# Kernel tuning notes

Hardware: AMD Instinct MI355X
Metric: run time of the kernel (lower is better)

The kernel has to match this reference:

```python
"""One inference step of a hybrid decoder trunk with parallel head groups (Hymba-style).

Each layer reads the residual stream x through ONE combined input projection whose
columns are split between two head groups:
  A) sliding-window grouped-query attention (window 128, 8 query heads, 2 KV heads,
     head_dim 64) with learned per-head attention sinks and ALiBi distance penalties,
     evaluated over banded blocks (each 128-query block reads its own and the previous
     128-key block);
  B) mLSTM matrix memory (4 heads, head_dim 128): causal depthwise conv (width 4) + SiLU
     on the q/k path, headwise q/k maps, exponential input gate, sigmoid forget gate,
     running-max stabiliser, chunkwise-parallel form with per-token causality.
Per-head normalised group outputs are concatenated into ONE output projection, then
DeepNorm post-LN residual, SwiGLU FFN, DeepNorm post-LN residual.
16 learned meta tokens are prepended to prompt sequences; they are preceded by 112
masked padding rows so that they fill their own leading block and the prompt tokens
start exactly on a block boundary.

Inputs:
  x_prompt   (BATCH, SEQ, D_MODEL)
  x_sample   (DEC_BATCH, DEC_SEQ, D_MODEL)
  cache_k, cache_v (DEPTH, DEC_BATCH, WINDOW, N_KV_HEADS, HEAD_DIM): keys/values of the
             last WINDOW positions of each running sequence (oldest first)
  state_conv (DEPTH, DEC_BATCH, CONV_W-1, MLSTM_W): last pre-conv mLSTM q/k-path inputs
  state_C    (DEPTH, DEC_BATCH, M_HEADS, M_HEAD_DIM, M_HEAD_DIM): stabilised C[v, k]
  state_n    (DEPTH, DEC_BATCH, M_HEADS, M_HEAD_DIM): stabilised normaliser
  state_m    (DEPTH, DEC_BATCH, M_HEADS): running-max stabiliser
  weights with a leading DEPTH axis; meta_tokens (N_META, D_MODEL).
Returns the tuple
  (y_prompt (BATCH, SEQ, D_MODEL), y_sample (DEC_BATCH, DEC_SEQ, D_MODEL),
   prompt_k, prompt_v (DEPTH, BATCH, WINDOW, N_KV_HEADS, HEAD_DIM),
   prompt_conv (DEPTH, BATCH, CONV_W-1, MLSTM_W),
   prompt_C (DEPTH, BATCH, M_HEADS, M_HEAD_DIM, M_HEAD_DIM),
   prompt_n (DEPTH, BATCH, M_HEADS, M_HEAD_DIM), prompt_m (DEPTH, BATCH, M_HEADS),
   sample_k, sample_v, sample_conv, sample_C, sample_n, sample_m  -- same layouts with DEC_BATCH)
"""
import jax, jax.numpy as jnp
from jax import lax
import numpy as np

D_MODEL = 1024
BATCH = 4
SEQ = 4096
DEPTH = 1
DEC_BATCH = 128
DEC_SEQ = 8

MIX_W = D_MODEL
ATT_W = MIX_W // 2
MLSTM_W = MIX_W - ATT_W
HEAD_DIM = 64
N_HEADS = ATT_W // HEAD_DIM
N_KV_HEADS = 2
GQA_GROUP = N_HEADS // N_KV_HEADS
KV_W = N_KV_HEADS * HEAD_DIM
WINDOW = 128
BLOCK = WINDOW
M_HEADS = 4
M_HEAD_DIM = MLSTM_W // M_HEADS
CONV_W = 4
N_META = 16
META_PAD = BLOCK - N_META
D_FF = -(-8 * D_MODEL // (3 * 256)) * 256
IN_SPLITS = (ATT_W, KV_W, KV_W, MLSTM_W, MLSTM_W, MLSTM_W, M_HEADS, M_HEADS)
IN_W = sum(IN_SPLITS)
ALIBI_SLOPES = tuple(2.0 ** (-8.0 * (h + 1) / N_HEADS) for h in range(N_HEADS))
DEEPNORM_ALPHA = (2.0 * DEPTH) ** 0.25
DEEPNORM_BETA = (8.0 * DEPTH) ** -0.25
EPS = 1e-5


def layer_norm(x, g, b):
    xf = x.astype(jnp.float32)
    mu = jnp.mean(xf, axis=-1, keepdims=True)
    var = jnp.mean(jnp.square(xf - mu), axis=-1, keepdims=True)
    y = (xf - mu) * lax.rsqrt(var + EPS) * g.astype(jnp.float32) + b.astype(jnp.float32)
    return y.astype(x.dtype)


def head_norm(h, g):
    hf = h.astype(jnp.float32)
    mu = jnp.mean(hf, axis=-1, keepdims=True)
    var = jnp.mean(jnp.square(hf - mu), axis=-1, keepdims=True)
    y = ((hf - mu) * lax.rsqrt(var + EPS)).reshape(h.shape[:-2] + (-1,))
    return (y * g.astype(jnp.float32)).astype(h.dtype)


def split_proj(x, w_in):
    z = x @ w_in
    bounds = np.cumsum(IN_SPLITS)[:-1].tolist()
    return jnp.split(z, bounds, axis=-1)


def causal_conv(ext, w_conv, b_conv):
    l = ext.shape[1] - (CONV_W - 1)
    y = b_conv
    for j in range(CONV_W):
        y = y + ext[:, j:j + l] * w_conv[j]
    return y


def swa_attend(q, k, v, key_valid, sinks):
    f32 = jnp.float32
    lq, lk = q.shape[2], k.shape[2]
    s = jnp.einsum('nbqkgd,nbskd->nbkgqs', q.astype(f32), k.astype(f32)) * (HEAD_DIM ** -0.5)
    dist = WINDOW + jnp.arange(lq)[:, None] - jnp.arange(lk)[None, :]
    band = (dist >= 0) & (dist < WINDOW)
    slopes = jnp.asarray(ALIBI_SLOPES, f32).reshape(N_KV_HEADS, GQA_GROUP)
    alibi = -slopes[:, :, None, None] * dist.astype(f32)
    mask = band[None] & key_valid[:, None, :]
    s = jnp.where(mask[None, :, None, None], s + alibi, -jnp.inf)
    sink = sinks.astype(f32).reshape(N_KV_HEADS, GQA_GROUP)[None, None, :, :, None, None]
    mx = jnp.maximum(jnp.max(s, axis=-1, keepdims=True), sink)
    p = jnp.exp(s - mx)
    p = p / (jnp.sum(p, axis=-1, keepdims=True) + jnp.exp(sink - mx))
    return jnp.einsum('nbkgqs,nbskd->nbqkgd', p, v.astype(f32)).astype(v.dtype)


def mlstm_inputs(c_act, vm, i_pre, f_pre, w_mq, w_mk, b_i, b_f):
    n, l, _ = c_act.shape
    ca = c_act.reshape(n, l, M_HEADS, M_HEAD_DIM)
    q = jnp.einsum('nlhd,hde->nhle', ca, w_mq)
    k = jnp.einsum('nlhd,hde->nhle', ca, w_mk) * (M_HEAD_DIM ** -0.5)
    v = vm.reshape(n, l, M_HEADS, M_HEAD_DIM).transpose(0, 2, 1, 3)
    logi = (i_pre + b_i).astype(jnp.float32).transpose(0, 2, 1)
    logf = jax.nn.log_sigmoid((f_pre + b_f).astype(jnp.float32)).transpose(0, 2, 1)
    return q, k, v, logi, logf


def mlstm_chunk(C_s, n_s, m_s, q, k, v, logi, logf):
    f32 = jnp.float32
    C_s, n_s, m_s = C_s.astype(f32), n_s.astype(f32), m_s.astype(f32)
    q, k, v = q.astype(f32), k.astype(f32), v.astype(f32)
    l = q.shape[-2]
    b = jnp.cumsum(logf, axis=-1)
    causal = jnp.tril(jnp.ones((l, l), bool))
    dmat = jnp.where(causal, b[..., :, None] - b[..., None, :] + logi[..., None, :], -jnp.inf)
    m_inter = b + m_s[..., None]
    m_t = jnp.maximum(m_inter, jnp.max(dmat, axis=-1))
    w_inter = jnp.exp(m_inter - m_t)
    sc = jnp.einsum('nhtk,nhsk->nhts', q, k) * jnp.exp(dmat - m_t[..., None])
    num = w_inter[..., None] * jnp.einsum('nhvk,nhtk->nhtv', C_s, q) + jnp.einsum('nhts,nhsv->nhtv', sc, v)
    den = w_inter * jnp.einsum('nhk,nhtk->nht', n_s, q) + jnp.sum(sc, axis=-1)
    h = num / jnp.maximum(jnp.abs(den), jnp.exp(-m_t))[..., None]
    m_end = m_t[..., -1]
    decay = jnp.exp(b[..., -1] + m_s - m_end)
    wk = jnp.exp(b[..., -1:] - b + logi - m_end[..., None])
    C_new = decay[..., None, None] * C_s + jnp.einsum('nhs,nhsv,nhsk->nhvk', wk, v, k)
    n_new = decay[..., None] * n_s + jnp.einsum('nhs,nhsk->nhk', wk, k)
    return h, (C_new, n_new, m_end)


def mix_and_ffn(x, att, h_m, o_pre, g_attn, g_mlstm, w_out, ln1_g, ln1_b, w_gate, w_up, w_down, ln2_g, ln2_b):
    o = jax.nn.sigmoid(o_pre).reshape(h_m.shape)
    y = jnp.concatenate([head_norm(att, g_attn), head_norm(o * h_m, g_mlstm)], axis=-1)
    x1 = layer_norm(DEEPNORM_ALPHA * x + y @ w_out, ln1_g, ln1_b)
    ffn = (jax.nn.silu(x1 @ w_gate) * (x1 @ w_up)) @ w_down
    return layer_norm(DEEPNORM_ALPHA * x1 + ffn, ln2_g, ln2_b)


def prompt_layer(x, valid, key_valid, w_in, w_conv, b_conv, w_mq, w_mk, b_i, b_f, attn_sinks,
                 g_attn, g_mlstm, w_out, ln1_g, ln1_b, w_gate, w_up, w_down, ln2_g, ln2_b):
    n, p, _ = x.shape
    nb = p // BLOCK
    q, k, v, c, vm, o_pre, i_pre, f_pre = split_proj(x, w_in)
    k = k.reshape(n, p, N_KV_HEADS, HEAD_DIM)
    v = v.reshape(n, p, N_KV_HEADS, HEAD_DIM)

    def band_blocks(t):
        tp = jnp.pad(t, ((0, 0), (BLOCK, 0), (0, 0), (0, 0))).reshape(n, nb + 1, BLOCK, N_KV_HEADS, HEAD_DIM)
        return jnp.concatenate([tp[:, :-1], tp[:, 1:]], axis=2)

    att = swa_attend(q.reshape(n, nb, BLOCK, N_KV_HEADS, GQA_GROUP, HEAD_DIM),
                     band_blocks(k), band_blocks(v), key_valid, attn_sinks).reshape(n, p, N_HEADS, HEAD_DIM)

    c = jnp.where(valid[None, :, None], c, jnp.zeros_like(c))
    c_act = jax.nn.silu(causal_conv(jnp.pad(c, ((0, 0), (CONV_W - 1, 0), (0, 0))), w_conv, b_conv))
    qm, km, vmh, logi, logf = mlstm_inputs(c_act, vm, i_pre, f_pre, w_mq, w_mk, b_i, b_f)
    logi = jnp.where(valid, logi, -jnp.inf)
    logf = jnp.where(valid, logf, 0.0)

    def chunks(t):
        return jnp.moveaxis(t.reshape(t.shape[:2] + (nb, BLOCK) + t.shape[3:]), 2, 0)

    f32 = jnp.float32
    init = (jnp.zeros((n, M_HEADS, M_HEAD_DIM, M_HEAD_DIM), f32),
            jnp.zeros((n, M_HEADS, M_HEAD_DIM), f32),
            jnp.zeros((n, M_HEADS), f32))

    def step(carry, xs):
        h, new = mlstm_chunk(carry[0], carry[1], carry[2], xs[0], xs[1], xs[2], xs[3], xs[4])
        return new, h

    (C_f, n_f, m_f), hs = lax.scan(step, init, (chunks(qm), chunks(km), chunks(vmh), chunks(logi), chunks(logf)))
    h_m = jnp.moveaxis(hs, 0, 2).reshape(n, M_HEADS, p, M_HEAD_DIM).transpose(0, 2, 1, 3).astype(x.dtype)
    y = mix_and_ffn(x, att, h_m, o_pre, g_attn, g_mlstm, w_out, ln1_g, ln1_b, w_gate, w_up, w_down, ln2_g, ln2_b)
    return y, (k[:, -WINDOW:], v[:, -WINDOW:], c[:, -(CONV_W - 1):], C_f, n_f, m_f)


def sample_layer(x, cache_k, cache_v, state_conv, state_C, state_n, state_m, w_in, w_conv, b_conv, w_mq, w_mk,
                 b_i, b_f, attn_sinks, g_attn, g_mlstm, w_out, ln1_g, ln1_b, w_gate, w_up, w_down, ln2_g, ln2_b):
    n, l, _ = x.shape
    q, k, v, c, vm, o_pre, i_pre, f_pre = split_proj(x, w_in)
    k_all = jnp.concatenate([cache_k, k.reshape(n, l, N_KV_HEADS, HEAD_DIM)], axis=1)
    v_all = jnp.concatenate([cache_v, v.reshape(n, l, N_KV_HEADS, HEAD_DIM)], axis=1)
    key_valid = jnp.ones((1, WINDOW + l), bool)
    att = swa_attend(q.reshape(n, 1, l, N_KV_HEADS, GQA_GROUP, HEAD_DIM), k_all[:, None], v_all[:, None],
                     key_valid, attn_sinks).reshape(n, l, N_HEADS, HEAD_DIM)

    ext = jnp.concatenate([state_conv, c], axis=1)
    c_act = jax.nn.silu(causal_conv(ext, w_conv, b_conv))
    qm, km, vmh, logi, logf = mlstm_inputs(c_act, vm, i_pre, f_pre, w_mq, w_mk, b_i, b_f)
    h, (C_f, n_f, m_f) = mlstm_chunk(state_C, state_n, state_m, qm, km, vmh, logi, logf)
    h_m = h.transpose(0, 2, 1, 3).astype(x.dtype)
    y = mix_and_ffn(x, att, h_m, o_pre, g_attn, g_mlstm, w_out, ln1_g, ln1_b, w_gate, w_up, w_down, ln2_g, ln2_b)
    return y, (k_all[:, -WINDOW:], v_all[:, -WINDOW:], ext[:, -(CONV_W - 1):], C_f, n_f, m_f)


def setup_inputs(seed: int = 0) -> dict:
    key = jax.random.key(seed)
    ks = jax.random.split(key, 32)
    f32 = jnp.float32

    def nrm(k, shape, scale):
        return jax.random.normal(k, shape, f32) * scale

    return {
        'x_prompt': nrm(ks[0], (BATCH, SEQ, D_MODEL), 1.0),
        'x_sample': nrm(ks[1], (DEC_BATCH, DEC_SEQ, D_MODEL), 1.0),
        'cache_k': nrm(ks[2], (DEPTH, DEC_BATCH, WINDOW, N_KV_HEADS, HEAD_DIM), 1.0),
        'cache_v': nrm(ks[3], (DEPTH, DEC_BATCH, WINDOW, N_KV_HEADS, HEAD_DIM), 1.0),
        'state_conv': nrm(ks[4], (DEPTH, DEC_BATCH, CONV_W - 1, MLSTM_W), 1.0),
        'state_C': nrm(ks[5], (DEPTH, DEC_BATCH, M_HEADS, M_HEAD_DIM, M_HEAD_DIM), 0.1),
        'state_n': nrm(ks[6], (DEPTH, DEC_BATCH, M_HEADS, M_HEAD_DIM), 0.1),
        'state_m': nrm(ks[7], (DEPTH, DEC_BATCH, M_HEADS), 1.0),
        'meta_tokens': nrm(ks[8], (N_META, D_MODEL), 1.0),
        'w_in': nrm(ks[9], (DEPTH, D_MODEL, IN_W), D_MODEL ** -0.5),
        'w_conv': nrm(ks[10], (DEPTH, CONV_W, MLSTM_W), CONV_W ** -0.5),
        'b_conv': nrm(ks[11], (DEPTH, MLSTM_W), 0.02),
        'w_mq': nrm(ks[12], (DEPTH, M_HEADS, M_HEAD_DIM, M_HEAD_DIM), M_HEAD_DIM ** -0.5),
        'w_mk': nrm(ks[13], (DEPTH, M_HEADS, M_HEAD_DIM, M_HEAD_DIM), M_HEAD_DIM ** -0.5),
        'b_i': nrm(ks[14], (DEPTH, M_HEADS), 0.1),
        'b_f': jnp.broadcast_to(jnp.linspace(3.0, 6.0, M_HEADS, dtype=f32), (DEPTH, M_HEADS)) + nrm(ks[15], (DEPTH, M_HEADS), 0.01),
        'attn_sinks': nrm(ks[16], (DEPTH, N_HEADS), 0.5),
        'g_attn': 1.0 + nrm(ks[17], (DEPTH, ATT_W), 0.02),
        'g_mlstm': 1.0 + nrm(ks[18], (DEPTH, MLSTM_W), 0.02),
        'w_out': nrm(ks[19], (DEPTH, MIX_W, D_MODEL), MIX_W ** -0.5 * DEEPNORM_BETA),
        'ln1_g': 1.0 + nrm(ks[20], (DEPTH, D_MODEL), 0.02),
        'ln1_b': nrm(ks[21], (DEPTH, D_MODEL), 0.02),
        'w_gate': nrm(ks[22], (DEPTH, D_MODEL, D_FF), D_MODEL ** -0.5),
        'w_up': nrm(ks[23], (DEPTH, D_MODEL, D_FF), D_MODEL ** -0.5),
        'w_down': nrm(ks[24], (DEPTH, D_FF, D_MODEL), D_FF ** -0.5 * DEEPNORM_BETA),
        'ln2_g': 1.0 + nrm(ks[25], (DEPTH, D_MODEL), 0.02),
        'ln2_b': nrm(ks[26], (DEPTH, D_MODEL), 0.02),
    }


def reference(x_prompt, x_sample, cache_k, cache_v, state_conv, state_C, state_n, state_m, meta_tokens,
              w_in, w_conv, b_conv, w_mq, w_mk, b_i, b_f, attn_sinks, g_attn, g_mlstm, w_out,
              ln1_g, ln1_b, w_gate, w_up, w_down, ln2_g, ln2_b):
    b, s, d = x_prompt.shape
    p = s + BLOCK
    meta = jnp.broadcast_to(meta_tokens[None].astype(x_prompt.dtype), (b, N_META, d))
    xp = jnp.concatenate([jnp.zeros((b, META_PAD, d), x_prompt.dtype), meta, x_prompt], axis=1)
    valid = jnp.arange(p) >= META_PAD
    nb = p // BLOCK
    key_pos = (jnp.arange(nb)[:, None] - 1) * BLOCK + jnp.arange(2 * BLOCK)[None, :]
    key_valid = key_pos >= META_PAD
    xs = x_sample
    p_states, s_states = [], []
    for layer in range(DEPTH):
        lw = (w_in[layer], w_conv[layer], b_conv[layer], w_mq[layer], w_mk[layer], b_i[layer], b_f[layer],
              attn_sinks[layer], g_attn[layer], g_mlstm[layer], w_out[layer], ln1_g[layer], ln1_b[layer],
              w_gate[layer], w_up[layer], w_down[layer], ln2_g[layer], ln2_b[layer])
        xp, ps = prompt_layer(xp, valid, key_valid, *lw)
        xs, ss = sample_layer(xs, cache_k[layer], cache_v[layer], state_conv[layer], state_C[layer],
                              state_n[layer], state_m[layer], *lw)
        p_states.append(ps)
        s_states.append(ss)
    pk, pv, pconv, pC, pn, pm = [jnp.stack(t) for t in zip(*p_states)]
    sk, sv, sconv, sC, sn, sm = [jnp.stack(t) for t in zip(*s_states)]
    y_prompt = xp[:, BLOCK:]
    return (y_prompt, xs, pk, pv, pconv, pC, pn, pm, sk, sv, sconv, sC, sn, sm)
```

## Files before the change

kernel.hip:

```cpp
#include <hip/hip_runtime.h>
#include <hip/hip_cooperative_groups.h>
#include <cstdio>
#include <cstdint>
namespace cg = cooperative_groups;
namespace pg8 {
#define PG8_LAS __attribute__((address_space(3)))
typedef unsigned short bf16_t;
typedef short bf16x8 __attribute__((ext_vector_type(8)));
typedef float f32x4 __attribute__((ext_vector_type(4)));
typedef unsigned u32x4 __attribute__((ext_vector_type(4)));
constexpr int BM = 256, BK = 64, HALF = 128, HTB = HALF * BK * 2  , STAGE_BYTES = 8 * HTB, NXCD = 8, WGM = 8;

__host__ __device__ __forceinline__ int lds_byte(int r, int c) { const int st = (r >> 4) * 2 + (c >> 5), rr = r & 15, cc = c & 31, ob = rr * 64 + cc * 2; return st * 1024 + (ob ^ (((ob >> 9) & 1) << 5)); }
__host__ __device__ __forceinline__ void stage_rc(int b, int& R, int& C) { const int st = b / 1024, sb = b % 1024, swz = sb ^ (((sb >> 9) & 1) << 5); R = (st >> 1) * 16 + swz / 64; C = (st & 1) * 32 + (swz % 64) / 2; }
__host__ __device__ __forceinline__ int perm32(int rho) { const int n = rho >> 4, i = rho & 15; return 8 * (i >> 2) + 4 * n + (i & 3); }

struct Unit { int pm, pn, koff, nt; };
struct Gemm { const bf16_t* A; const bf16_t* Bt; int M, N, K; };

struct StaticOrder {
    int nM, nN, nwg, G, c, ntf;
    __host__ __device__ void init(int M, int N, int G_, int c_, int K_ = 1024) { nM = M / BM; nN = N / BM; nwg = nM * nN; G = G_; c = c_; ntf = K_ / BK; }
    __host__ __device__ bool next(int i, Unit& u) const {
        const long L = (long)i * G + c; if (L >= nwg) return false;
        map((int)L, u); return true;
    }
    __host__ __device__ void map(int wgid, Unit& u) const {
        { const int q = nwg / NXCD, r = nwg % NXCD, xcd = wgid % NXCD, off = wgid / NXCD; wgid = (xcd < r ? xcd * (q + 1) : r * (q + 1) + (xcd - r) * q) + off; }
        const int nig = WGM * nN, gid = wgid / nig, fm = gid * WGM, gsz = (nM - fm) < WGM ? (nM - fm) : WGM;
        u.pm = fm + ((wgid % nig) % gsz); u.pn = (wgid % nig) / gsz; u.koff = 0; u.nt = ntf;
    }
    __device__ __forceinline__ void a_ready(const Unit&) const {}
    __device__ __forceinline__ void done(const Unit&) const {}
};

__device__ __forceinline__ unsigned cvt_pk_bf16(float lo, float hi) { unsigned r; asm volatile("v_cvt_pk_bf16_f32 %0, %1, %2" : "=v"(r) : "v"(lo), "v"(hi)); return r; }
typedef float f32x2 __attribute__((ext_vector_type(2)));
template <int S> struct TailOrder {
    StaticOrder so; int ntf;
    __host__ __device__ void init(int N, int G_, int c_, int K_) { so.init(16384, N, G_, c_, K_); ntf = K_ / BK; }
    __host__ __device__ bool next(int i, Unit& u) const {
        const long L = (long)i * so.G + so.c;
        if (L >= so.nwg + 16 * S) return false;
        const bool tail = L >= so.nwg;
        Unit a; so.map(tail ? 0 : (int)L, a);
        const int q = tail ? (int)(L - so.nwg) : 0, tile = q / S, sp = q - tile * S;
        u.pm = tail ? 64 + (tile >> 2) : a.pm; u.pn = tail ? (tile & 3) : a.pn; u.nt = tail ? ntf / S : ntf; u.koff = tail ? sp * (ntf / S) * BK : 0; return true;
    }
    __device__ __forceinline__ void a_ready(const Unit&) const {}
    __device__ __forceinline__ void done(const Unit&) const {}
};
struct EpiStoreBf16 {
    static constexpr bool PERM = true, AFTER_DRAIN = false;
    bf16_t* O; int ldc;
    __device__ __forceinline__ void operator()(const f32x4 (&acc)[2][2][4][2], const Unit& u, int wr, int wc, int fr, int fq) const {
        const int row0 = u.pm * BM + wr * 64 + fr, col0 = u.pn * BM + wc * 32 + 8 * fq;
#pragma unroll
        for (int ai = 0; ai < 2; ++ai)
#pragma unroll
            for (int m = 0; m < 4; ++m) { bf16_t* rowp = O + (size_t)(row0 + ai * HALF + m * 16) * ldc + col0;
#pragma unroll
                for (int bj = 0; bj < 2; ++bj) { const f32x4 v0 = acc[ai][bj][m][0], v1 = acc[ai][bj][m][1];
                    u32x4 w; w.x = cvt_pk_bf16(v0[0], v0[1]); w.y = cvt_pk_bf16(v0[2], v0[3]); w.z = cvt_pk_bf16(v1[0], v1[1]); w.w = cvt_pk_bf16(v1[2], v1[3]);
                    *(u32x4*)(rowp + bj * HALF) = w; } }
    }
};
__device__ __forceinline__ float silu_f(float g) { return g * __builtin_amdgcn_rcpf(1.0f + __expf(-g)); }
struct EpiSwiGLU {
    static constexpr bool PERM = true, AFTER_DRAIN = false;
    bf16_t* H; int ldh;
    __device__ __forceinline__ void operator()(const f32x4 (&acc)[2][2][4][2], const Unit& u, int wr, int wc, int fr, int fq) const {
        const int row0 = u.pm * BM + wr * 64 + fr, col0 = u.pn * HALF + wc * 32 + 8 * fq;
#pragma unroll
        for (int ai = 0; ai < 2; ++ai)
#pragma unroll
            for (int m = 0; m < 4; ++m) { bf16_t* rowp = H + (size_t)(row0 + ai * HALF + m * 16) * ldh + col0;
                const f32x4 g0 = acc[ai][0][m][0], g1 = acc[ai][0][m][1], u0 = acc[ai][1][m][0], u1 = acc[ai][1][m][1];
                u32x4 w; w.x = cvt_pk_bf16(silu_f(g0[0]) * u0[0], silu_f(g0[1]) * u0[1]); w.y = cvt_pk_bf16(silu_f(g0[2]) * u0[2], silu_f(g0[3]) * u0[3]);
                w.z = cvt_pk_bf16(silu_f(g1[0]) * u1[0], silu_f(g1[1]) * u1[1]); w.w = cvt_pk_bf16(silu_f(g1[2]) * u1[2], silu_f(g1[3]) * u1[3]);
                *(u32x4*)rowp = w; }
    }
};
template <bool BASE_BF16, int NS0, int KPER, long OFF0, long OFF1>
struct EpiResSlab {
    static constexpr bool PERM = false, AFTER_DRAIN = false;
    const void* base; bf16_t* out; float* wsf;
    __device__ __forceinline__ void operator()(const f32x4 (&acc)[2][2][4][2], const Unit& u, int wr, int wc, int fr, int fq) const {
        typedef unsigned u32x2v __attribute__((ext_vector_type(2)));
        constexpr int ld = 1024; constexpr float alpha = 1.189207115002721f;
        const int col0 = u.pn * BM + wc * 32 + 4 * fq;
        if (u.pm < 64) {
            const size_t t0 = (size_t)(u.pm * BM) * ld;
            f32x4 t[2][2][4][2];
#pragma unroll
            for (int ai = 0; ai < 2; ++ai)
#pragma unroll
                for (int m = 0; m < 4; ++m) { const int r = ai * HALF + wr * 64 + m * 16 + fr;
#pragma unroll
                    for (int bj = 0; bj < 2; ++bj)
#pragma unroll
                        for (int n = 0; n < 2; ++n) { const size_t o = t0 + (size_t)r * ld + col0 + bj * HALF + n * 16; f32x4 bv;
                            if (BASE_BF16) { const u32x2v w = *(const u32x2v*)((const bf16_t*)base + o); bv = (f32x4){__uint_as_float(w.x << 16), __uint_as_float(w.x & 0xffff0000u), __uint_as_float(w.y << 16), __uint_as_float(w.y & 0xffff0000u)}; }
                            else bv = *(const f32x4*)((const float*)base + o);
                            t[ai][bj][m][n] = bv * alpha + acc[ai][bj][m][n]; } }
            asm volatile("s_waitcnt vmcnt(0)" ::: "memory");
#pragma unroll
            for (int ai = 0; ai < 2; ++ai)
#pragma unroll
                for (int m = 0; m < 4; ++m) { const int r = ai * HALF + wr * 64 + m * 16 + fr;
#pragma unroll
                    for (int bj = 0; bj < 2; ++bj)
#pragma unroll
                        for (int n = 0; n < 2; ++n) { const size_t o = t0 + (size_t)r * ld + col0 + bj * HALF + n * 16;
                            u32x2v ow; ow.x = cvt_pk_bf16(t[ai][bj][m][n][0], t[ai][bj][m][n][1]); ow.y = cvt_pk_bf16(t[ai][bj][m][n][2], t[ai][bj][m][n][3]); *(u32x2v*)(out + o) = ow; } }
        } else {
            const int sp = u.koff / KPER;
            float* ot = wsf + (sp < NS0 ? OFF0 + (long)sp * 1048576 : OFF1 + (long)(sp - NS0) * 1048576) + (long)((u.pm - 64) * BM) * ld;
#pragma unroll
            for (int ai = 0; ai < 2; ++ai)
#pragma unroll
                for (int m = 0; m < 4; ++m) { const int r = ai * HALF + wr * 64 + m * 16 + fr;
#pragma unroll
                    for (int bj = 0; bj < 2; ++bj)
#pragma unroll
                        for (int n = 0; n < 2; ++n) *(f32x4*)(ot + (size_t)r * ld + col0 + bj * HALF + n * 16) = acc[ai][bj][m][n]; }
        }
    }
};
template <class Epi, class Sched, bool ALIGN_EPI = false, bool SP2 = false, bool VARK = false>
__device__ __forceinline__ void gemm_phase(PG8_LAS unsigned char* lds, const Gemm g, const Sched S, const Epi E) {
    int tid_ = threadIdx.x; asm volatile("" : "+v"(tid_));
    const int tid = tid_, wid = __builtin_amdgcn_readfirstlane(tid >> 6), lane = tid & 63, wr = wid >> 2, wc = wid & 3, fr = lane & 15, fq = lane >> 4;
    const int K = g.K;
    unsigned voffA[2], voffB[2];
#pragma unroll
    for (int i = 0; i < 2; ++i) { int R, C; stage_rc(tid * 16 + i * 8192, R, C); const int Rb = Epi::PERM ? ((R & ~31) + perm32(R & 31)) : R;
        voffA[i] = (unsigned)(R * K + C) * 2u; voffB[i] = (unsigned)(Rb * K + C) * 2u; }
    const size_t kstep = (size_t)(BK * 2);
    const size_t hstep = (size_t)HALF * K * 2;
    const size_t tstep = 2 * hstep;
    const unsigned ldsw = (unsigned)wid * 1024u;
    const int aoff = lds_byte(wr * 64 + fr, fq * 8), boff = lds_byte(wc * 32 + fr, fq * 8);
#define PG8_SA(b, h) (((b) * 2 + (h)) * HTB)
#define PG8_SB(b, h) ((4 + (b) * 2 + (h)) * HTB)
#define PG8_STAGE(bufoff, gbase, voff) do { _Pragma("unroll") for (int _i = 0; _i < 2; ++_i) \
        __builtin_amdgcn_global_load_lds((const unsigned*)((const char*)(gbase) + (voff)[_i]), (PG8_LAS unsigned*)(lds + (bufoff) + ldsw + _i * 8192), 16, 0, 0); } while (0)
#define PG8_LDA(dst, b, h) do { _Pragma("unroll") for (int m = 0; m < 4; ++m) _Pragma("unroll") for (int k = 0; k < 2; ++k) dst[m][k] = *(const PG8_LAS bf16x8*)(lds + PG8_SA(b, h) + aoff + m * 2048 + k * 1024); } while (0)
#define PG8_LDB(dst, b, h) do { _Pragma("unroll") for (int n = 0; n < 2; ++n) _Pragma("unroll") for (int k = 0; k < 2; ++k) dst[n][k] = *(const PG8_LAS bf16x8*)(lds + PG8_SB(b, h) + boff + n * 2048 + k * 1024); } while (0)
#define PG8_MMA(ai, bj, At, Bt) do { __builtin_amdgcn_s_setprio(1); _Pragma("unroll") for (int m = 0; m < 4; ++m) _Pragma("unroll") for (int n = 0; n < 2; ++n) _Pragma("unroll") for (int k = 0; k < 2; ++k) \
        acc[ai][bj][m][n] = __builtin_amdgcn_mfma_f32_16x16x32_bf16(Bt[n][k], At[m][k], acc[ai][bj][m][n], 0, 0, 0); __builtin_amdgcn_s_setprio(0); } while (0)
#define PG8_WAIT_V(n) asm volatile("s_waitcnt vmcnt(" #n ")" ::: "memory")
#define PG8_WAIT_L(n) asm volatile("s_waitcnt lgkmcnt(" #n ")" ::: "memory")
#define PG8_BAR __builtin_amdgcn_s_barrier()
#define PG8_SCHED __builtin_amdgcn_sched_barrier(0)
    Unit cur, nxt; int ui = 0;
    if (!S.next(0, cur)) return;
    f32x4 acc[2][2][4][2];
#pragma unroll
    for (int a = 0; a < 2; ++a)
#pragma unroll
        for (int b = 0; b < 2; ++b)
#pragma unroll
            for (int m = 0; m < 4; ++m)
#pragma unroll
                for (int n = 0; n < 2; ++n) acc[a][b][m][n] = (f32x4){0.f, 0.f, 0.f, 0.f};
    bf16x8 At[4][2], B0[2][2], B1[2][2];
    const char* cA = (const char*)g.A + (size_t)cur.pm * tstep + (VARK ? (size_t)cur.koff * 2 : 0); const char* cB = (const char*)g.Bt + (size_t)cur.pn * tstep + (VARK ? (size_t)cur.koff * 2 : 0);
    S.a_ready(cur);
    if constexpr (SP2) {
        PG8_STAGE(PG8_SB(0, 0), cB, voffB); PG8_STAGE(PG8_SB(0, 1), cB + hstep, voffB); PG8_STAGE(PG8_SA(0, 0), cA, voffA); PG8_STAGE(PG8_SA(0, 1), cA + hstep, voffA);
        if (wr == 1) PG8_BAR;
        PG8_WAIT_V(2); PG8_BAR;
        PG8_STAGE(PG8_SB(1, 0), cB + kstep, voffB); PG8_STAGE(PG8_SA(1, 0), cA + kstep, voffA); PG8_STAGE(PG8_SB(1, 1), cB + hstep + kstep, voffB);
        PG8_WAIT_V(6); PG8_BAR;
    } else {
        PG8_STAGE(PG8_SB(0, 0), cB, voffB); PG8_STAGE(PG8_SA(0, 0), cA, voffA); PG8_STAGE(PG8_SB(0, 1), cB + hstep, voffB); PG8_STAGE(PG8_SA(0, 1), cA + hstep, voffA);
        if (wr == 1) PG8_BAR;
        PG8_WAIT_V(4); PG8_BAR;
        PG8_STAGE(PG8_SB(1, 0), cB + kstep, voffB); PG8_STAGE(PG8_SA(1, 0), cA + kstep, voffA); PG8_STAGE(PG8_SB(1, 1), cB + hstep + kstep, voffB);
        PG8_WAIT_V(6); PG8_BAR;
    }
    for (;;) {
        const bool has_next = S.next(ui + 1, nxt);
        const char* nA = has_next ? (const char*)g.A + (size_t)nxt.pm * tstep + (VARK ? (size_t)nxt.koff * 2 : 0) : cA; const char* nB = has_next ? (const char*)g.Bt + (size_t)nxt.pn * tstep + (VARK ? (size_t)nxt.koff * 2 : 0) : cB;
        const int nt = VARK ? cur.nt : K / BK;
        for (int t = 0; t < nt; t += 2) {
            const bool last = (t == nt - 2);
            const char* a1 = cA + (size_t)(t + 1) * kstep;
            const char* a2 = last ? nA : cA + (size_t)(t + 2) * kstep; const char* b2 = last ? nB : cB + (size_t)(t + 2) * kstep;
            const char* a3 = a2 + kstep; const char* b3 = b2 + kstep;
            if (last && has_next) S.a_ready(nxt);
            if constexpr (SP2) {
            PG8_LDB(B0, 0, 0); PG8_LDB(B1, 0, 1); PG8_SCHED; PG8_LDA(At, 0, 0); PG8_STAGE(PG8_SA(1, 1), a1 + hstep, voffA);
            PG8_WAIT_V(8); PG8_WAIT_L(0); PG8_BAR; PG8_MMA(0, 0, At, B0); PG8_MMA(0, 1, At, B1); PG8_BAR; PG8_SCHED;
            PG8_LDA(At, 0, 1); PG8_STAGE(PG8_SB(0, 0), b2, voffB); PG8_STAGE(PG8_SB(0, 1), b2 + hstep, voffB); PG8_STAGE(PG8_SA(0, 0), a2, voffA);
            PG8_WAIT_V(8); PG8_WAIT_L(0); PG8_BAR; PG8_MMA(1, 0, At, B0); PG8_MMA(1, 1, At, B1); PG8_BAR; PG8_SCHED;
            PG8_LDB(B0, 1, 0); PG8_LDB(B1, 1, 1); PG8_SCHED; PG8_LDA(At, 1, 0); PG8_STAGE(PG8_SA(0, 1), a2 + hstep, voffA);
            PG8_WAIT_V(8); PG8_WAIT_L(0); PG8_BAR; PG8_MMA(0, 0, At, B0); PG8_MMA(0, 1, At, B1); PG8_BAR; PG8_SCHED;
            PG8_LDA(At, 1, 1); PG8_STAGE(PG8_SB(1, 0), b3, voffB); PG8_STAGE(PG8_SB(1, 1), b3 + hstep, voffB); PG8_STAGE(PG8_SA(1, 0), a3, voffA);
            PG8_WAIT_V(8); PG8_WAIT_L(0); PG8_BAR; PG8_MMA(1, 0, At, B0); PG8_MMA(1, 1, At, B1); PG8_BAR; PG8_SCHED;
            } else {
            PG8_LDB(B0, 0, 0); PG8_SCHED; PG8_LDA(At, 0, 0); PG8_STAGE(PG8_SA(1, 1), a1 + hstep, voffA);
            PG8_WAIT_L(8); PG8_BAR; PG8_WAIT_L(0); PG8_MMA(0, 0, At, B0); PG8_BAR; PG8_SCHED;
            PG8_LDB(B1, 0, 1); PG8_STAGE(PG8_SB(0, 0), b2, voffB);
            PG8_BAR; PG8_WAIT_L(0); PG8_MMA(0, 1, At, B1); PG8_BAR;
            PG8_LDA(At, 0, 1); PG8_STAGE(PG8_SA(0, 0), a2, voffA);
            PG8_BAR; PG8_WAIT_L(0); PG8_MMA(1, 0, At, B0); PG8_BAR; PG8_SCHED;
            PG8_STAGE(PG8_SB(0, 1), b2 + hstep, voffB);
            PG8_WAIT_V(6); PG8_BAR; PG8_MMA(1, 1, At, B1); PG8_BAR;
            PG8_LDB(B0, 1, 0); PG8_SCHED; PG8_LDA(At, 1, 0); PG8_STAGE(PG8_SA(0, 1), a2 + hstep, voffA);
            PG8_WAIT_L(8); PG8_BAR; PG8_WAIT_L(0); PG8_MMA(0, 0, At, B0); PG8_BAR; PG8_SCHED;
            PG8_LDB(B1, 1, 1); PG8_STAGE(PG8_SB(1, 0), b3, voffB);
            PG8_BAR; PG8_WAIT_L(0); PG8_MMA(0, 1, At, B1); PG8_BAR;
            PG8_LDA(At, 1, 1); PG8_STAGE(PG8_SA(1, 0), a3, voffA);
            PG8_BAR; PG8_WAIT_L(0); PG8_MMA(1, 0, At, B0); PG8_BAR; PG8_SCHED;
            PG8_STAGE(PG8_SB(1, 1), b3 + hstep, voffB);
            PG8_WAIT_V(6); PG8_BAR; PG8_MMA(1, 1, At, B1); PG8_BAR;
            }
        }
        if constexpr (ALIGN_EPI) { if (wr == 0) PG8_BAR; }
        if constexpr (!Epi::AFTER_DRAIN) { E(acc, cur, wr, wc, fr, fq); S.done(cur); }
        if (!has_next) break;
#pragma unroll
        for (int a = 0; a < 2; ++a)
#pragma unroll
            for (int b = 0; b < 2; ++b)
#pragma unroll
                for (int m = 0; m < 4; ++m)
#pragma unroll
                    for (int n = 0; n < 2; ++n) acc[a][b][m][n] = (f32x4){0.f, 0.f, 0.f, 0.f};
        cur = nxt; cA = nA; cB = nB; ++ui;
        if constexpr (ALIGN_EPI) { if (wr == 1) PG8_BAR; }
    }
    PG8_WAIT_V(0);
    if constexpr (!ALIGN_EPI) { if (wr == 0) PG8_BAR; }
    PG8_BAR;
    if constexpr (Epi::AFTER_DRAIN) { E.fused(acc, cur, wr, wc, fr, fq, lds, wid, lane); S.done(cur); }
#undef PG8_SA
#undef PG8_SB
#undef PG8_STAGE
#undef PG8_LDA
#undef PG8_LDB
#undef PG8_MMA
#undef PG8_WAIT_V
#undef PG8_WAIT_L
#undef PG8_BAR
#undef PG8_SCHED
}
}

#define LAS __attribute__((address_space(3)))
typedef unsigned short bf16;
typedef unsigned v4u __attribute__((ext_vector_type(4)));
typedef unsigned v2u __attribute__((ext_vector_type(2)));
typedef float f32x4 __attribute__((ext_vector_type(4)));
typedef float f32x2 __attribute__((ext_vector_type(2)));
typedef short bf16x8 __attribute__((ext_vector_type(8)));
#define MFMA16(a, b, c) __builtin_amdgcn_mfma_f32_16x16x32_bf16((a), (b), (c), 0, 0, 0)
#define LDS_WAIT() asm volatile("s_waitcnt lgkmcnt(0)" ::: "memory")

constexpr int NTHR = 512;
constexpr int MROWS = 17920, MMAIN = 17408, R_SAMPLE = 16384, R_BLK0 = 17408;
constexpr int ZW = 2304, INW = 2312, DFF = 2816;
constexpr int ZC_K = 512, ZC_V = 640, ZC_C = 768, ZC_VM = 1280, ZC_O = 1792;
constexpr float ALPHA = 1.189207115002721f, LN_EPS = 1e-5f, KSCALE = 0.08838834764831845f;
enum { I_XP = 0, I_XS, I_CK, I_CV, I_SCONV, I_SC, I_SN, I_SM, I_META, I_WIN, I_WCONV, I_BCONV, I_WMQ, I_WMK, I_BI, I_BF, I_SINK, I_GATT, I_GML, I_WOUT, I_LN1G, I_LN1B, I_WGATE, I_WUP, I_WDOWN, I_LN2G, I_LN2B };
constexpr size_t O_YP = 0, O_YS = 16777216, O_PK = O_YS + 1048576, O_PV = O_PK + 65536, O_PCONV = O_PV + 65536, O_PC = O_PCONV + 6144, O_PN = O_PC + 262144, O_PM = O_PN + 2048,
                 O_SK = O_PM + 16, O_SV = O_SK + 2097152, O_SCONV = O_SV + 2097152, O_SC = O_SCONV + 196608, O_SN = O_SC + 8388608, O_SM = O_SN + 65536, O_END = O_SM + 512;
static_assert(O_END == 31072784, "output size");
constexpr size_t MiB = 1u << 20;
constexpr size_t WS_WIN = 1 * MiB, WS_WOUT = 6 * MiB, WS_WGU = 8 * MiB, WS_WDN = 19 * MiB, WS_WMQ = 25 * MiB, WS_WMK = 25 * MiB + 131072;
constexpr size_t WS_GATES = 26 * MiB, WS_SCAL = 27 * MiB, WS_CSUM = 27 * MiB + 32768, WS_DN = 27 * MiB + 65536, WS_NS = 27 * MiB + 524288;
constexpr size_t WS_XB = 29 * MiB, WS_DC = 29 * MiB, WS_Z = 64 * MiB, WS_QM = 143 * MiB, WS_KM = 143 * MiB + (size_t)MROWS * 512 * 2, WS_CS = 178 * MiB, WS_Y = 195 * MiB;
constexpr size_t WS_T1 = 29 * MiB, WS_X1B = 97 * MiB, WS_H = 131 * MiB, WS_X1S = 229 * MiB  , WS_SLABB = 233 * MiB  , WS_SLABA = 29 * MiB  , WS_T2B = 61 * MiB  , WS_TOKG = 249 * MiB  , WS_END = 251 * MiB;
static_assert(WS_KM + (size_t)MROWS * 512 * 2 <= WS_CS && WS_Z + (size_t)MROWS * ZW * 2 <= WS_QM && WS_H + (size_t)MMAIN * DFF * 2 <= WS_END && WS_T1 + (size_t)MMAIN * 4096 <= WS_X1B, "ws map");
constexpr int LDS_BYTES = 132096;

struct Params { const float* in[27]; float* out; unsigned char* ws; int ph_lo, ph_hi; };

__device__ __forceinline__ int row_of(int b, int pos) { return pos >= 128 ? b * 4096 + (pos - 128) : R_BLK0 + b * 128 + pos; }
__device__ __forceinline__ float bflo(unsigned w) { return __uint_as_float(w << 16); }
__device__ __forceinline__ float bfhi(unsigned w) { return __uint_as_float(w & 0xffff0000u); }
__device__ __forceinline__ float bf2f(unsigned short h) { return __uint_as_float(((unsigned)h) << 16); }
__device__ __forceinline__ unsigned pk2(float lo, float hi) { return pg8::cvt_pk_bf16(lo, hi); }
__device__ __forceinline__ unsigned short f2bf1(float x) { return (unsigned short)(pg8::cvt_pk_bf16(x, 0.f) & 0xffffu); }
__device__ __forceinline__ float wave_sum(float v) {
#pragma unroll
    for (int o = 1; o < 64; o <<= 1) v += __shfl_xor(v, o);
    return v;
}
__device__ __forceinline__ float quad_sum(float v) { v += __shfl_xor(v, 16); v += __shfl_xor(v, 32); return v; }
__device__ __forceinline__ float quad_max(float v) { v = fmaxf(v, __shfl_xor(v, 16)); v = fmaxf(v, __shfl_xor(v, 32)); return v; }
__device__ __forceinline__ float sigmoid_f(float x) { return 1.0f / (1.0f + __expf(-x)); }
__device__ __forceinline__ float logsig_f(float x) { return fminf(x, 0.f) - __logf(1.0f + __expf(-fabsf(x))); }
__device__ __forceinline__ void unpack8(const v4u r, float (&x)[8]) { x[0] = bflo(r.x); x[1] = bfhi(r.x); x[2] = bflo(r.y); x[3] = bfhi(r.y); x[4] = bflo(r.z); x[5] = bfhi(r.z); x[6] = bflo(r.w); x[7] = bfhi(r.w); }
__device__ __forceinline__ unsigned elem16(const v4u r, int e) { const unsigned w = (e >> 1) == 0 ? r.x : (e >> 1) == 1 ? r.y : (e >> 1) == 2 ? r.z : r.w; return (e & 1) ? (w >> 16) : (w & 0xffffu); }
__device__ __forceinline__ void store_vt(LAS bf16* VT, int stride, int c0, int s0, const v4u (&raw)[4]) {
#pragma unroll
    for (int e = 0; e < 8; ++e) { v2u o; o.x = elem16(raw[0], e) | (elem16(raw[1], e) << 16); o.y = elem16(raw[2], e) | (elem16(raw[3], e) << 16);
        *(LAS v2u*)(VT + (c0 + e) * stride + s0) = o; }
}
__device__ __forceinline__ bf16x8 mk8(const v2u lo, const v2u hi) { v4u t; t.x = lo.x; t.y = lo.y; t.z = hi.x; t.w = hi.y; return __builtin_bit_cast(bf16x8, t); }
__device__ __forceinline__ bf16x8 pack8(const float (&p)[8]) { v4u t; t.x = pk2(p[0], p[1]); t.y = pk2(p[2], p[3]); t.z = pk2(p[4], p[5]); t.w = pk2(p[6], p[7]); return __builtin_bit_cast(bf16x8, t); }

__device__ __forceinline__ void tr_item(const float* W, int ldw, int k0, int n0, bf16* WT, int drow0, int ldk, LAS float* scr, int lane) {
#pragma unroll
    for (int i = 0; i < 8; ++i) { const int kk = 8 * i + (lane >> 3), c4 = lane & 7; const f32x4 v = *(const f32x4*)(W + (size_t)(k0 + kk) * ldw + n0 + 4 * c4);
        LAS float* d = scr + kk * 33 + 4 * c4; d[0] = v[0]; d[1] = v[1]; d[2] = v[2]; d[3] = v[3]; }
    LDS_WAIT();
    const int c = lane & 7;
#pragma unroll
    for (int j = 0; j < 4; ++j) { const int n = (lane >> 3) + 8 * j; const LAS float* s = scr + (8 * c) * 33 + n;
        v4u o; o.x = pk2(s[0 * 33], s[1 * 33]); o.y = pk2(s[2 * 33], s[3 * 33]); o.z = pk2(s[4 * 33], s[5 * 33]); o.w = pk2(s[6 * 33], s[7 * 33]);
        *(v4u*)(WT + (size_t)(drow0 + n) * ldk + k0 + 8 * c) = o; }
    LDS_WAIT();
}
__device__ __forceinline__ void scan_vals(const float (&li)[2], const float (&lf)[2], int lane, float (&bb)[2], float (&aa)[2], float (&mx)[2]) {
    const float s = lf[0] + lf[1]; float sc = s;
#pragma unroll
    for (int o = 1; o < 64; o <<= 1) { const float n = __shfl_up(sc, o); if (lane >= o) sc += n; }
    const float excl = sc - s;
    bb[0] = excl + lf[0]; bb[1] = bb[0] + lf[1];
    aa[0] = li[0] - bb[0]; aa[1] = li[1] - bb[1];
    float pc = fmaxf(aa[0], aa[1]);
#pragma unroll
    for (int o = 1; o < 64; o <<= 1) { const float n = __shfl_up(pc, o); if (lane >= o) pc = fmaxf(pc, n); }
    float exm = __shfl_up(pc, 1); if (lane == 0) exm = -INFINITY;
    mx[0] = fmaxf(exm, aa[0]); mx[1] = fmaxf(mx[0], aa[1]);
}
__device__ __forceinline__ void p0_load_row(const Params& p, int R, int lane, f32x4 (&v)[4]) {
    const float* src = nullptr;
    if (R < R_SAMPLE) src = p.in[I_XP] + (size_t)R * 1024;
    else if (R < R_BLK0) src = p.in[I_XS] + (size_t)(R - R_SAMPLE) * 1024;
    else { const int pp = (R - R_BLK0) & 127; if (pp >= 112) src = p.in[I_META] + (size_t)(pp - 112) * 1024; }
    if (src) {
#pragma unroll
        for (int j = 0; j < 4; ++j) v[j] = ((const f32x4*)src)[lane + 64 * j];
    } else {
#pragma unroll
        for (int j = 0; j < 4; ++j) v[j] = (f32x4){0.f, 0.f, 0.f, 0.f};
    }
}
__device__ __forceinline__ void p0_prologue(const Params& p, LAS unsigned char* lds, int tid) {
    const int lane = tid & 63, wave = __builtin_amdgcn_readfirstlane(tid >> 6);
    LAS float* scr = (LAS float*)(lds + wave * 16384);
    unsigned char* ws = p.ws;
    const int gw = (int)blockIdx.x * 8 + wave, NGW = (int)gridDim.x * 8;
    {
        f32x4 wa[4][4], wb[4][4];
        {
            LAS float* wl = (LAS float*)lds;
            for (int k = tid; k < 1024; k += NTHR) { const float* wp = p.in[I_WIN] + (size_t)k * INW + ZW; *(LAS f32x4*)(wl + k * 8) = *(const f32x4*)wp; *(LAS f32x4*)(wl + k * 8 + 4) = *(const f32x4*)(wp + 4); }
            __syncthreads();
#pragma unroll
            for (int j = 0; j < 4; ++j)
#pragma unroll
                for (int e = 0; e < 4; ++e) { const LAS float* wp = wl + (4 * lane + 256 * j + e) * 8; wa[j][e] = *(const LAS f32x4*)wp; wb[j][e] = *(const LAS f32x4*)(wp + 4); }
            __syncthreads();
        }
        bf16* Xb = (bf16*)(ws + WS_XB); float* gates = (float*)(ws + WS_GATES);
        f32x4 v[4];
        int R = gw; if (R < MROWS) p0_load_row(p, R, lane, v);
        while (R < MROWS) {
            const int Rn = R + NGW; f32x4 vn[4];
            if (Rn < MROWS) p0_load_row(p, Rn, lane, vn);
            f32x4 ga = {0.f, 0.f, 0.f, 0.f}, gb = {0.f, 0.f, 0.f, 0.f};
            unsigned long long* o8 = (unsigned long long*)(Xb + (size_t)R * 1024) + lane;
#pragma unroll
            for (int j = 0; j < 4; ++j) {
                o8[64 * j] = (unsigned long long)pk2(v[j][0], v[j][1]) | ((unsigned long long)pk2(v[j][2], v[j][3]) << 32);
#pragma unroll
                for (int e = 0; e < 4; ++e) { ga += wa[j][e] * v[j][e]; gb += wb[j][e] * v[j][e]; }
            }
#pragma unroll
            for (int e = 0; e < 4; ++e) { ga[e] = wave_sum(ga[e]); gb[e] = wave_sum(gb[e]); }
            if (lane == 0) { *(f32x4*)(gates + (size_t)R * 8) = ga; *(f32x4*)(gates + (size_t)R * 8 + 4) = gb; }
#pragma unroll
            for (int j = 0; j < 4; ++j) v[j] = vn[j];
            R = Rn;
        }
    }
    constexpr int I_IN = 16 * 72, I_OUT = 16 * 32, I_G = 16 * 88, I_D = 44 * 32, I_M = 32;
    constexpr int NIT = I_IN + I_OUT + 2 * I_G + I_D + 2 * I_M;
    for (int it = gw; it < NIT; it += NGW) {
        int r = it;
        if (r < I_IN) { const int kb = r / 72, nb = r % 72; tr_item(p.in[I_WIN], INW, 64 * kb, 32 * nb, (bf16*)(ws + WS_WIN), 32 * nb, 1024, scr, lane); continue; } r -= I_IN;
        if (r < I_OUT) { const int kb = r / 32, nb = r % 32; tr_item(p.in[I_WOUT], 1024, 64 * kb, 32 * nb, (bf16*)(ws + WS_WOUT), 32 * nb, 1024, scr, lane); continue; } r -= I_OUT;
        if (r < I_G) { const int kb = r / 88, nb = r % 88, n0 = 32 * nb; tr_item(p.in[I_WGATE], DFF, 64 * kb, n0, (bf16*)(ws + WS_WGU), (n0 >> 7) * 256 + (n0 & 127), 1024, scr, lane); continue; } r -= I_G;
        if (r < I_G) { const int kb = r / 88, nb = r % 88, n0 = 32 * nb; tr_item(p.in[I_WUP], DFF, 64 * kb, n0, (bf16*)(ws + WS_WGU), (n0 >> 7) * 256 + 128 + (n0 & 127), 1024, scr, lane); continue; } r -= I_G;
        if (r < I_D) { const int kb = r / 32, nb = r % 32; tr_item(p.in[I_WDOWN], 1024, 64 * kb, 32 * nb, (bf16*)(ws + WS_WDN), 32 * nb, DFF, scr, lane); continue; } r -= I_D;
        if (r < I_M) { const int h = r >> 3, kb = (r >> 2) & 1, nb = r & 3; tr_item(p.in[I_WMQ] + h * 16384, 128, 64 * kb, 32 * nb, (bf16*)(ws + WS_WMQ) + h * 16384, 32 * nb, 128, scr, lane); continue; } r -= I_M;
        { const int h = r >> 3, kb = (r >> 2) & 1, nb = r & 3; tr_item(p.in[I_WMK] + h * 16384, 128, 64 * kb, 32 * nb, (bf16*)(ws + WS_WMK) + h * 16384, 32 * nb, 128, scr, lane); }
    }
}

__device__ __forceinline__ void chunk_scan(const float* gates, const float* b_i, const float* b_f, int b, int j, int h, int lane, float (&bb)[2], float (&aa)[2], float (&mx)[2]) {
    const int R0 = row_of(b, 128 * j);
    float li[2], lf[2];
#pragma unroll
    for (int i = 0; i < 2; ++i) { const int t = 2 * lane + i, pos = 128 * j + t; const float* g = gates + (size_t)(R0 + t) * 8;
        const float ip = g[h] + b_i[h], fp = g[4 + h] + b_f[h]; const bool valid = pos >= 112;
        li[i] = valid ? ip : -INFINITY; lf[i] = valid ? logsig_f(fp) : 0.f; }
    scan_vals(li, lf, lane, bb, aa, mx);
}

template <bool SAMPLE>
__device__ __forceinline__ void unit_mlstm_a(const Params& p, LAS unsigned char* lds, int tid, int b, int j, int h) {
    const int lane = tid & 63, wave = __builtin_amdgcn_readfirstlane(tid >> 6);
    LAS bf16* CA = (LAS bf16*)lds; LAS bf16* VT = (LAS bf16*)(lds + 34816); LAS bf16* KT = (LAS bf16*)(lds + 69632);
    LAS float* wk = (LAS float*)(lds + 104448); LAS float* sB = wk + 128; LAS float* sM = sB + 64;
    unsigned char* ws = p.ws;
    const bf16* Z = (const bf16*)(ws + WS_Z); const float* gates = (const float*)(ws + WS_GATES);
    const int u = SAMPLE ? 0 : (b * 33 + j) * 4 + h, R0 = SAMPLE ? R_SAMPLE + 128 * b : row_of(b, 128 * j);
    {
        const int rg = tid >> 4, c8 = tid & 15, col = 128 * h + 8 * c8;
        float wc[4][8], bc[8];
#pragma unroll
        for (int jj = 0; jj < 4; ++jj) { const f32x4 a0 = *(const f32x4*)(p.in[I_WCONV] + jj * 512 + col), a1 = *(const f32x4*)(p.in[I_WCONV] + jj * 512 + col + 4);
            wc[jj][0] = a0[0]; wc[jj][1] = a0[1]; wc[jj][2] = a0[2]; wc[jj][3] = a0[3]; wc[jj][4] = a1[0]; wc[jj][5] = a1[1]; wc[jj][6] = a1[2]; wc[jj][7] = a1[3]; }
        { const f32x4 a0 = *(const f32x4*)(p.in[I_BCONV] + col), a1 = *(const f32x4*)(p.in[I_BCONV] + col + 4);
            bc[0] = a0[0]; bc[1] = a0[1]; bc[2] = a0[2]; bc[3] = a0[3]; bc[4] = a1[0]; bc[5] = a1[1]; bc[6] = a1[2]; bc[7] = a1[3]; }
        float x[7][8];
#pragma unroll
        for (int i = 0; i < 7; ++i) { const int lt = 4 * rg + i - 3; v4u raw = {0u, 0u, 0u, 0u};
            if (SAMPLE) {
                if (i >= 3 || (rg & 1)) { raw = *(const v4u*)(Z + (size_t)(R0 + lt) * ZW + ZC_C + col); unpack8(raw, x[i]); }
                else { const float* sp = p.in[I_SCONV] + (size_t)((16 * b + (rg >> 1)) * 3 + i) * 512 + col; const f32x4 a0 = *(const f32x4*)sp, a1 = *(const f32x4*)(sp + 4);
                    x[i][0] = a0[0]; x[i][1] = a0[1]; x[i][2] = a0[2]; x[i][3] = a0[3]; x[i][4] = a1[0]; x[i][5] = a1[1]; x[i][6] = a1[2]; x[i][7] = a1[3]; }
            } else {
                if (lt >= 0) raw = *(const v4u*)(Z + (size_t)(R0 + lt) * ZW + ZC_C + col);
                else if (j > 0) raw = *(const v4u*)(Z + (size_t)row_of(b, 128 * j + lt) * ZW + ZC_C + col);
                unpack8(raw, x[i]); } }
#pragma unroll
        for (int r = 0; r < 4; ++r) { float y[8];
#pragma unroll
            for (int e = 0; e < 8; ++e) { const float t = bc[e] + wc[0][e] * x[r][e] + wc[1][e] * x[r + 1][e] + wc[2][e] * x[r + 2][e] + wc[3][e] * x[r + 3][e]; y[e] = t * sigmoid_f(t); }
            v4u o; o.x = pk2(y[0], y[1]); o.y = pk2(y[2], y[3]); o.z = pk2(y[4], y[5]); o.w = pk2(y[6], y[7]);
            *(LAS v4u*)(CA + (4 * rg + r) * 136 + 8 * c8) = o; }
        if (!SAMPLE) { v4u raw[4];
#pragma unroll
            for (int r = 0; r < 4; ++r) raw[r] = *(const v4u*)(Z + (size_t)(R0 + 4 * rg + r) * ZW + ZC_VM + col);
            store_vt(VT, 136, 8 * c8, 4 * rg, raw); }
    }
    if (!SAMPLE && wave == 0) {
        float bb[2], aa[2], mx[2]; chunk_scan(gates, p.in[I_BI], p.in[I_BF], b, j, h, lane, bb, aa, mx);
        const float Bc = __shfl(bb[1], 63), Ml = __shfl(mx[1], 63), Mref = (Ml == -INFINITY) ? 0.f : Ml;
        wk[2 * lane] = __expf(aa[0] - Mref); wk[2 * lane + 1] = __expf(aa[1] - Mref);
        float* tg = (float*)(ws + WS_TOKG) + ((size_t)(R0 + 2 * lane) * 4 + h) * 4;
        *(f32x4*)tg = (f32x4){aa[0], bb[0], mx[0], 0.f}; *(f32x4*)(tg + 16) = (f32x4){aa[1], bb[1], mx[1], 0.f};
        if (lane == 0) *(f32x2*)((float*)(ws + WS_CSUM) + 2 * u) = (f32x2){Bc, Ml};
    }
    __syncthreads();
    const int wr = wave >> 1, wcn = wave & 1, fr = lane & 15, fq = lane >> 4;
    {
        f32x4 aq[2][4], ak[2][4];
#pragma unroll
        for (int mi = 0; mi < 2; ++mi)
#pragma unroll
            for (int ni = 0; ni < 4; ++ni) { aq[mi][ni] = (f32x4){0.f, 0.f, 0.f, 0.f}; ak[mi][ni] = (f32x4){0.f, 0.f, 0.f, 0.f}; }
        const bf16* Wq = (const bf16*)(ws + WS_WMQ) + h * 16384; const bf16* Wk = (const bf16*)(ws + WS_WMK) + h * 16384;
#pragma unroll
        for (int kk = 0; kk < 4; ++kk) { bf16x8 a[2];
#pragma unroll
            for (int mi = 0; mi < 2; ++mi) a[mi] = *(const LAS bf16x8*)(CA + (32 * wr + 16 * mi + fr) * 136 + 32 * kk + 8 * fq);
#pragma unroll
            for (int ni = 0; ni < 4; ++ni) { const int off = (64 * wcn + 16 * ni + fr) * 128 + 32 * kk + 8 * fq;
                const bf16x8 bq = *(const bf16x8*)(Wq + off), bk = *(const bf16x8*)(Wk + off);
#pragma unroll
                for (int mi = 0; mi < 2; ++mi) { aq[mi][ni] = MFMA16(a[mi], bq, aq[mi][ni]); ak[mi][ni] = MFMA16(a[mi], bk, ak[mi][ni]); } } }
        bf16* QM = (bf16*)(ws + WS_QM); bf16* KM = (bf16*)(ws + WS_KM);
#pragma unroll
        for (int mi = 0; mi < 2; ++mi)
#pragma unroll
            for (int ni = 0; ni < 4; ++ni) { const int col = 64 * wcn + 16 * ni + fr, rowb = 32 * wr + 16 * mi + 4 * fq; float kw[4];
#pragma unroll
                for (int r = 0; r < 4; ++r) { const int row = rowb + r; const size_t o = (size_t)(R0 + row) * 512 + 128 * h + col;
                    QM[o] = f2bf1(aq[mi][ni][r]); const float kv = ak[mi][ni][r] * KSCALE; KM[o] = f2bf1(kv); kw[r] = SAMPLE ? 0.f : kv * wk[row]; }
                if (!SAMPLE) { v2u o2; o2.x = pk2(kw[0], kw[1]); o2.y = pk2(kw[2], kw[3]); *(LAS v2u*)(KT + col * 136 + rowb) = o2; } }
    }
    __syncthreads();
    if (!SAMPLE) {
        f32x4 dc[2][4];
#pragma unroll
        for (int mi = 0; mi < 2; ++mi)
#pragma unroll
            for (int ni = 0; ni < 4; ++ni) dc[mi][ni] = (f32x4){0.f, 0.f, 0.f, 0.f};
#pragma unroll
        for (int kk = 0; kk < 4; ++kk) { bf16x8 a[2], bfr[4];
#pragma unroll
            for (int mi = 0; mi < 2; ++mi) a[mi] = *(const LAS bf16x8*)(VT + (32 * wr + 16 * mi + fr) * 136 + 32 * kk + 8 * fq);
#pragma unroll
            for (int ni = 0; ni < 4; ++ni) bfr[ni] = *(const LAS bf16x8*)(KT + (64 * wcn + 16 * ni + fr) * 136 + 32 * kk + 8 * fq);
#pragma unroll
            for (int mi = 0; mi < 2; ++mi)
#pragma unroll
                for (int ni = 0; ni < 4; ++ni) dc[mi][ni] = MFMA16(a[mi], bfr[ni], dc[mi][ni]); }
        float* DCu = (float*)(ws + WS_DC) + (size_t)u * 16384;
#pragma unroll
        for (int mi = 0; mi < 2; ++mi)
#pragma unroll
            for (int ni = 0; ni < 4; ++ni)
#pragma unroll
                for (int r = 0; r < 4; ++r) DCu[(32 * wr + 16 * mi + 4 * fq + r) * 128 + 64 * wcn + 16 * ni + fr] = dc[mi][ni][r];
        if (tid < 128) { float s = 0.f;
            for (int ss = 0; ss < 128; ss += 2) { const unsigned w = *(const LAS unsigned*)(KT + tid * 136 + ss); s += bflo(w) + bfhi(w); }
            ((float*)(ws + WS_DN))[u * 128 + tid] = s; }
    }
    __syncthreads();
}

__device__ __forceinline__ void attn_core(const LAS bf16* Ks, int ksd, const LAS bf16* VT, int vsd, int p0, int qi, int smin, const bf16x8 (&Qf)[2], float slope, float sink,
                                          const float* g_attn_h, bf16* yrow, bool store, int fr, int fq) {
    f32x4 gat[4];
#pragma unroll
    for (int dt = 0; dt < 4; ++dt) gat[dt] = *(const f32x4*)(g_attn_h + 16 * dt + 4 * fq);
    float sc[5][8]; float mxv = -INFINITY;
#pragma unroll
    for (int pi = 0; pi < 5; ++pi) { const int pp = p0 + pi; f32x4 s0 = {0.f, 0.f, 0.f, 0.f}, s1 = {0.f, 0.f, 0.f, 0.f};
#pragma unroll
        for (int kk = 0; kk < 2; ++kk) { const bf16x8 a0 = *(const LAS bf16x8*)(Ks + (32 * pp + fr) * ksd + 32 * kk + 8 * fq), a1 = *(const LAS bf16x8*)(Ks + (32 * pp + 16 + fr) * ksd + 32 * kk + 8 * fq);
            s0 = MFMA16(a0, Qf[kk], s0); s1 = MFMA16(a1, Qf[kk], s1); }
#pragma unroll
        for (int r = 0; r < 4; ++r) {
            { const int s = 32 * pp + 4 * fq + r, dist = 128 + qi - s; const bool ok = dist >= 0 && dist < 128 && s >= smin; const float v = ok ? s0[r] * 0.125f - slope * (float)dist : -INFINITY; sc[pi][r] = v; mxv = fmaxf(mxv, v); }
            { const int s = 32 * pp + 16 + 4 * fq + r, dist = 128 + qi - s; const bool ok = dist >= 0 && dist < 128 && s >= smin; const float v = ok ? s1[r] * 0.125f - slope * (float)dist : -INFINITY; sc[pi][4 + r] = v; mxv = fmaxf(mxv, v); }
        } }
    mxv = fmaxf(quad_max(mxv), sink);
    float psum = 0.f; f32x4 o[4];
#pragma unroll
    for (int dt = 0; dt < 4; ++dt) o[dt] = (f32x4){0.f, 0.f, 0.f, 0.f};
#pragma unroll
    for (int pi = 0; pi < 5; ++pi) { const int pp = p0 + pi; float pv[8];
#pragma unroll
        for (int i = 0; i < 8; ++i) { pv[i] = __expf(sc[pi][i] - mxv); psum += pv[i]; }
        const bf16x8 Pf = pack8(pv);
#pragma unroll
        for (int dt = 0; dt < 4; ++dt) { const LAS bf16* vp = VT + (16 * dt + fr) * vsd + 32 * pp + 4 * fq;
            o[dt] = MFMA16(mk8(*(const LAS v2u*)vp, *(const LAS v2u*)(vp + 16)), Pf, o[dt]); } }
    psum = quad_sum(psum);
    const float inv = 1.0f / (psum + __expf(sink - mxv));
    float sum = 0.f;
#pragma unroll
    for (int dt = 0; dt < 4; ++dt) { o[dt] = o[dt] * inv; sum += (o[dt][0] + o[dt][1]) + (o[dt][2] + o[dt][3]); }
    const float mean = quad_sum(sum) * (1.0f / 64.0f); float q = 0.f;
#pragma unroll
    for (int dt = 0; dt < 4; ++dt) { o[dt] = o[dt] - mean; q += (o[dt][0] * o[dt][0] + o[dt][1] * o[dt][1]) + (o[dt][2] * o[dt][2] + o[dt][3] * o[dt][3]); }
    const float rstd = 1.0f / sqrtf(quad_sum(q) * (1.0f / 64.0f) + LN_EPS);
    if (store) {
#pragma unroll
        for (int dt = 0; dt < 4; ++dt) o[dt] = o[dt] * rstd * gat[dt];
#pragma unroll
        for (int dt = 0; dt < 4; ++dt) { const int d0 = 16 * dt + 4 * fq; v2u w; w.x = pk2(o[dt][0], o[dt][1]); w.y = pk2(o[dt][2], o[dt][3]); *(v2u*)(yrow + d0) = w; }
    }
}
__device__ __forceinline__ void unit_attn_prompt(const Params& p, LAS unsigned char* lds, int tid, int b, int blk, int head) {
    const int lane = tid & 63, wave = __builtin_amdgcn_readfirstlane(tid >> 6), fr = lane & 15, fq = lane >> 4, kvh = head >> 2;
    LAS bf16* Ks = (LAS bf16*)lds; LAS bf16* VT = (LAS bf16*)(lds + 36864);
    const bf16* Z = (const bf16*)(p.ws + WS_Z);
    { const int key = tid >> 1, half = tid & 1, R = row_of(b, 128 * (blk - 1) + key);
#pragma unroll
      for (int i = 0; i < 4; ++i) *(LAS v4u*)(Ks + key * 72 + 32 * half + 8 * i) = *(const v4u*)(Z + (size_t)R * ZW + ZC_K + 64 * kvh + 32 * half + 8 * i); }
    { const int kg = tid >> 3, dg = tid & 7; v4u raw[4];
#pragma unroll
      for (int r = 0; r < 4; ++r) raw[r] = *(const v4u*)(Z + (size_t)row_of(b, 128 * (blk - 1) + 4 * kg + r) * ZW + ZC_V + 64 * kvh + 8 * dg);
      store_vt(VT, 264, 8 * dg, 4 * kg, raw); }
    const int qi = 16 * wave + fr, Rq = b * 4096 + 128 * (blk - 1) + qi;
    bf16x8 Qf[2];
#pragma unroll
    for (int kk = 0; kk < 2; ++kk) Qf[kk] = *(const bf16x8*)(Z + (size_t)Rq * ZW + 64 * head + 32 * kk + 8 * fq);
    __syncthreads();
    attn_core(Ks, 72, VT, 264, wave >> 1, qi, 112 - 128 * (blk - 1), Qf, exp2f(-(float)(head + 1)), p.in[I_SINK][head], p.in[I_GATT] + 64 * head,
              (bf16*)(p.ws + WS_Y) + (size_t)Rq * 1024 + 64 * head, true, fr, fq);
    __syncthreads();
}
__device__ __forceinline__ void unit_attn_sample(const Params& p, LAS unsigned char* lds, int tid, int n) {
    const int lane = tid & 63, wave = __builtin_amdgcn_readfirstlane(tid >> 6), fr = lane & 15, fq = lane >> 4, head = wave, kvh = head >> 2;
    LAS bf16* Ks = (LAS bf16*)lds; LAS bf16* VT = (LAS bf16*)(lds + 46080);
    const bf16* Z = (const bf16*)(p.ws + WS_Z);
    for (int t = tid; t < 2560; t += NTHR) { const int c = t & 7, key = (t >> 3) % 160, kv = t / 1280; v4u o = {0u, 0u, 0u, 0u};
        if (key < 128) { const float* s = p.in[I_CK] + ((size_t)(n * 128 + key) * 2 + kv) * 64 + 8 * c; const f32x4 a = *(const f32x4*)s, bq = *(const f32x4*)(s + 4);
            o.x = pk2(a[0], a[1]); o.y = pk2(a[2], a[3]); o.z = pk2(bq[0], bq[1]); o.w = pk2(bq[2], bq[3]); }
        else if (key < 136) o = *(const v4u*)(Z + (size_t)(R_SAMPLE + 8 * n + key - 128) * ZW + ZC_K + 64 * kv + 8 * c);
        *(LAS v4u*)(Ks + (kv * 160 + key) * 72 + 8 * c) = o; }
    for (int t = tid; t < 640; t += NTHR) { const int dg = t & 7, kg = (t >> 3) % 40, kv = t / 320; v4u raw[4];
#pragma unroll
        for (int r = 0; r < 4; ++r) { const int key = 4 * kg + r; v4u o = {0u, 0u, 0u, 0u};
            if (key < 128) { const float* s = p.in[I_CV] + ((size_t)(n * 128 + key) * 2 + kv) * 64 + 8 * dg; const f32x4 a = *(const f32x4*)s, bq = *(const f32x4*)(s + 4);
                o.x = pk2(a[0], a[1]); o.y = pk2(a[2], a[3]); o.z = pk2(bq[0], bq[1]); o.w = pk2(bq[2], bq[3]); }
            else if (key < 136) o = *(const v4u*)(Z + (size_t)(R_SAMPLE + 8 * n + key - 128) * ZW + ZC_V + 64 * kv + 8 * dg);
            raw[r] = o; }
        store_vt(VT + kv * 64 * 168, 168, 8 * dg, 4 * kg, raw); }
    __syncthreads();
    const int qi = fr, Rq = R_SAMPLE + 8 * n + (fr & 7);
    bf16x8 Qf[2];
#pragma unroll
    for (int kk = 0; kk < 2; ++kk) { v4u q = *(const v4u*)(Z + (size_t)Rq * ZW + 64 * head + 32 * kk + 8 * fq); if (fr >= 8) q = (v4u){0u, 0u, 0u, 0u}; Qf[kk] = __builtin_bit_cast(bf16x8, q); }
    attn_core(Ks + kvh * 160 * 72, 72, VT + kvh * 64 * 168, 168, 0, qi, 0, Qf, exp2f(-(float)(head + 1)), p.in[I_SINK][head], p.in[I_GATT] + 64 * head,
              (bf16*)(p.ws + WS_Y) + (size_t)Rq * 1024 + 64 * head, fr < 8, fr, fq);
    __syncthreads();
}

__device__ __forceinline__ void unit_mlstm_sample(const Params& p, LAS unsigned char* lds, int tid, int n0, int h) {
    const int lane = tid & 63, wave = __builtin_amdgcn_readfirstlane(tid >> 6);
    constexpr int PST = 5504;
#define SB_PTRS(pp) LAS float* ca = (LAS float*)lds + (pp) * PST; LAS float* qs = ca + 1024; LAS float* ks = qs + 1024; LAS float* vs = ks + 1024; LAS float* hs = vs + 1024; LAS float* sm = hs + 1024; \
    LAS float* s_li = sm, *s_lf = sm + 8, *s_ga = sm + 16, *s_mu = sm + 24, *s_wi = sm + 32, *s_mt = sm + 40, *s_wk = sm + 48, *s_nq = sm + 56, *s_Sd = sm + 64, *s_sc = sm + 128, *s_raw = sm + 136; \
    (void)ca; (void)qs; (void)ks; (void)vs; (void)hs; (void)s_li; (void)s_lf; (void)s_ga; (void)s_mu; (void)s_wi; (void)s_mt; (void)s_wk; (void)s_nq; (void)s_Sd; (void)s_sc; (void)s_raw;
    const bf16* Z = (const bf16*)(p.ws + WS_Z); const float* gates = (const float*)(p.ws + WS_GATES);
    const int vv = tid >> 2, part = tid & 3;
    float C[2][32]; float og0[2], og1[2];
#pragma unroll
    for (int pp = 0; pp < 2; ++pp) { const int n = n0 + 64 * pp, nh = n * 4 + h, R0 = R_SAMPLE + 8 * n;
        const float* cp = p.in[I_SC] + ((size_t)nh * 128 + vv) * 128 + 32 * part;
#pragma unroll
        for (int i = 0; i < 8; ++i) { const f32x4 c4 = *(const f32x4*)(cp + 4 * i); C[pp][4 * i] = c4[0]; C[pp][4 * i + 1] = c4[1]; C[pp][4 * i + 2] = c4[2]; C[pp][4 * i + 3] = c4[3]; }
        og0[pp] = bf2f(Z[(size_t)(R0 + 2 * part) * ZW + ZC_O + 128 * h + vv]); og1[pp] = bf2f(Z[(size_t)(R0 + 2 * part + 1) * ZW + ZC_O + 128 * h + vv]); }
#pragma unroll
    for (int pp = 0; pp < 2; ++pp) { SB_PTRS(pp) const int n = n0 + 64 * pp, nh = n * 4 + h, R0 = R_SAMPLE + 8 * n;
        const int l = tid >> 6, cc = tid & 63; const size_t o = (size_t)(R0 + l) * 512 + 128 * h + 2 * cc;
        const unsigned qw = *(const unsigned*)((const bf16*)(p.ws + WS_QM) + o), kw = *(const unsigned*)((const bf16*)(p.ws + WS_KM) + o);
        const unsigned vw = *(const unsigned*)(Z + (size_t)(R0 + l) * ZW + ZC_VM + 128 * h + 2 * cc);
        qs[l * 128 + 2 * cc] = bflo(qw); qs[l * 128 + 2 * cc + 1] = bfhi(qw); ks[l * 128 + 2 * cc] = bflo(kw); ks[l * 128 + 2 * cc + 1] = bfhi(kw);
        vs[l * 128 + 2 * cc] = bflo(vw); vs[l * 128 + 2 * cc + 1] = bfhi(vw);
        if (tid < 128) ca[tid] = p.in[I_SN][(size_t)nh * 128 + tid];
        if (tid < 8) { const float* g = gates + (size_t)(R0 + tid) * 8; s_li[tid] = g[h] + p.in[I_BI][h]; s_lf[tid] = logsig_f(g[4 + h] + p.in[I_BF][h]); }
    }
    __syncthreads();
    if (tid < 16) {
        const int pp = tid >> 3, l8 = tid & 7; SB_PTRS(pp) const int nh = (n0 + 64 * pp) * 4 + h;
        const float m_s = p.in[I_SM][nh]; float bsum = 0.f, mxr = -INFINITY, a = 0.f;
        for (int l = 0; l <= l8; ++l) { bsum += s_lf[l]; a = s_li[l] - bsum; mxr = fmaxf(mxr, a); }
        const float mu = fmaxf(m_s, mxr), mu_last = __shfl(mu, 8 * pp + 7), mt = bsum + mu;
        s_ga[l8] = a; s_mu[l8] = mu; s_wi[l8] = __expf(m_s - mu); s_mt[l8] = mt; s_wk[l8] = __expf(a - mu_last);
        if (l8 == 7) { s_sc[0] = __expf(m_s - mu_last); p.out[O_SM + nh] = mt; }
    }
    if (tid >= 64 && tid < 64 + 288) {
        const int id2 = (tid - 64) >> 1, pq = tid & 1, pp = id2 >= 72 ? 1 : 0, id = id2 - 72 * pp; SB_PTRS(pp)
        const LAS float* ap = qs + (id < 64 ? (id >> 3) : (id - 64)) * 128 + 64 * pq; const LAS float* bp = (id < 64 ? ks + (id & 7) * 128 : ca) + 64 * pq;
        float dot = 0.f;
#pragma unroll
        for (int k = 0; k < 64; ++k) dot += ap[k] * bp[k];
        dot += __shfl_xor(dot, 1);
        if (pq == 0) s_raw[id] = dot; }
    __syncthreads();
    if (tid < 144) { const int pp = tid >= 72 ? 1 : 0, r = tid - 72 * pp; SB_PTRS(pp)
        if (r < 64) { const int t = r >> 3, s2 = r & 7; s_Sd[r] = (s2 <= t) ? s_raw[r] * __expf(s_ga[s2] - s_mu[t]) : 0.f; }
        else s_nq[r - 64] = s_raw[r]; }
    __syncthreads();
#pragma unroll
    for (int pp = 0; pp < 2; ++pp) { SB_PTRS(pp) const int nh = (n0 + 64 * pp) * 4 + h; const float decay = s_sc[0];
#pragma unroll
        for (int t = 0; t < 8; ++t) { float s = 0.f;
#pragma unroll
            for (int k = 0; k < 32; ++k) s += C[pp][k] * qs[t * 128 + 32 * part + k];
            s += __shfl_xor(s, 1); s += __shfl_xor(s, 2);
            if ((t >> 1) == part) { float num = s_wi[t] * s, den = s_wi[t] * s_nq[t];
#pragma unroll
                for (int s2 = 0; s2 < 8; ++s2) { const float w = s_Sd[t * 8 + s2]; num += w * vs[s2 * 128 + vv]; den += w; }
                const float hval = num / fmaxf(fabsf(den), __expf(-s_mt[t]));
                hs[t * 128 + vv] = sigmoid_f((t & 1) ? og1[pp] : og0[pp]) * hval; } }
        float wv[8];
#pragma unroll
        for (int s2 = 0; s2 < 8; ++s2) wv[s2] = s_wk[s2] * vs[s2 * 128 + vv];
        float* op = p.out + O_SC + ((size_t)nh * 128 + vv) * 128 + 32 * part;
#pragma unroll
        for (int i = 0; i < 8; ++i) { f32x4 o4;
#pragma unroll
            for (int e = 0; e < 4; ++e) { float acc = decay * C[pp][4 * i + e];
#pragma unroll
                for (int s2 = 0; s2 < 8; ++s2) acc += wv[s2] * ks[s2 * 128 + 32 * part + 4 * i + e];
                o4[e] = acc; }
            *(f32x4*)(op + 4 * i) = o4; }
        if (tid < 128) { float acc = decay * ca[tid];
#pragma unroll
            for (int s2 = 0; s2 < 8; ++s2) acc += s_wk[s2] * ks[s2 * 128 + tid];
            p.out[O_SN + (size_t)nh * 128 + tid] = acc; }
    }
    __syncthreads();
#pragma unroll
    for (int pp = 0; pp < 2; ++pp) { SB_PTRS(pp) const int R0 = R_SAMPLE + 8 * (n0 + 64 * pp);
        const int t = wave; const float v0 = hs[t * 128 + 2 * lane], v1 = hs[t * 128 + 2 * lane + 1];
        const float mean = wave_sum(v0 + v1) * (1.0f / 128.0f); const float d0 = v0 - mean, d1 = v1 - mean;
        const float rstd = 1.0f / sqrtf(wave_sum(d0 * d0 + d1 * d1) * (1.0f / 128.0f) + LN_EPS);
        const float* g = p.in[I_GML] + 128 * h + 2 * lane;
        *(unsigned*)((bf16*)(p.ws + WS_Y) + (size_t)(R0 + t) * 1024 + 512 + 128 * h + 2 * lane) = pk2(d0 * rstd * g[0], d1 * rstd * g[1]);
    }
    __syncthreads();
#undef SB_PTRS
}

__device__ __forceinline__ void p2_copies(const Params& p, int tid) {
    const bf16* Z = (const bf16*)(p.ws + WS_Z); float* out = p.out;
    const int gt = blockIdx.x * NTHR + tid, GS = gridDim.x * NTHR;
    constexpr int NA = 2 * 128 * 3840;
    for (int i0 = gt; i0 < NA; i0 += 4 * GS) { f32x4 v[4]; size_t dst[4];
#pragma unroll
        for (int k = 0; k < 4; ++k) { const int i = i0 + k * GS; if (i < NA) { const int which = i >= NA / 2, r = i - which * (NA / 2), n = r / 3840, o4 = r - n * 3840;
            v[k] = *(const f32x4*)(p.in[which ? I_CV : I_CK] + (size_t)n * 16384 + 1024 + 4 * o4); dst[k] = (which ? O_SV : O_SK) + (size_t)n * 16384 + 4 * o4; } }
#pragma unroll
        for (int k = 0; k < 4; ++k) if (i0 + k * GS < NA) *(f32x4*)(out + dst[k]) = v[k]; }
    constexpr int B0 = 2 * 16384, B1 = B0 + 1536, B2 = B1 + 2 * 32768, NBq = B2 + 49152;
    for (int i0 = gt; i0 < NBq; i0 += 2 * GS) { v2u raw[2]; size_t dstv[2];
#pragma unroll
        for (int k = 0; k < 2; ++k) { const int i = i0 + k * GS; if (i < NBq) {
            int row, col; size_t dst;
            if (i < B0) { const int which = i >= 16384, r = i & 16383, b = r >> 12, w = (r >> 5) & 127, c4 = r & 31; row = b * 4096 + 3968 + w; col = (which ? ZC_V : ZC_K) + 4 * c4; dst = (which ? O_PV : O_PK) + (size_t)r * 4; }
            else if (i < B1) { const int r = i - B0, b = r / 384, rr = (r / 128) % 3, c4 = r & 127; row = b * 4096 + 4093 + rr; col = ZC_C + 4 * c4; dst = O_PCONV + (size_t)r * 4; }
            else if (i < B2) { const int r0 = i - B1, which = r0 >= 32768, r = r0 & 32767, n = r >> 8, w = (r >> 5) & 7, c4 = r & 31; row = R_SAMPLE + 8 * n + w; col = (which ? ZC_V : ZC_K) + 4 * c4;
                dst = (which ? O_SV : O_SK) + (size_t)n * 16384 + (size_t)(120 + w) * 128 + 4 * c4; }
            else { const int r = i - B2, n = r / 384, rr = (r / 128) % 3, c4 = r & 127; row = R_SAMPLE + 8 * n + 5 + rr; col = ZC_C + 4 * c4; dst = O_SCONV + (size_t)r * 4; }
            raw[k] = *(const v2u*)(Z + (size_t)row * ZW + col); dstv[k] = dst; } }
#pragma unroll
        for (int k = 0; k < 2; ++k) if (i0 + k * GS < NBq) *(f32x4*)(out + dstv[k]) = (f32x4){bflo(raw[k].x), bfhi(raw[k].x), bflo(raw[k].y), bfhi(raw[k].y)}; }
}

__device__ __forceinline__ void p3_scan(const Params& p, int tid) {
    unsigned char* ws = p.ws; const float* DC = (const float*)(ws + WS_DC); const float* DN = (const float*)(ws + WS_DN); const float* CSUM = (const float*)(ws + WS_CSUM);
    float* SCAL = (float*)(ws + WS_SCAL); bf16* CS = (bf16*)(ws + WS_CS); float* NS = (float*)(ws + WS_NS);
    for (int g = blockIdx.x * NTHR + tid; g < 131072; g += gridDim.x * NTHR) {
        const int bh = g >> 13, b = bh >> 2, h = bh & 3, e2 = g & 8191;
        float c0 = 0.f, c1 = 0.f, m = 0.f;
        for (int jb = 0; jb < 33; jb += 11) { f32x2 d[11], cs[11];
#pragma unroll
            for (int i = 0; i < 11; ++i) { const int u = (b * 33 + jb + i) * 4 + h; d[i] = *(const f32x2*)(DC + (size_t)u * 16384 + 2 * e2); cs[i] = *(const f32x2*)(CSUM + 2 * u); }
#pragma unroll
            for (int i = 0; i < 11; ++i) { const int u = (b * 33 + jb + i) * 4 + h; *(unsigned*)(CS + (size_t)u * 16384 + 2 * e2) = pk2(c0, c1);
                const float Ml = cs[i][1], mu = fmaxf(m, Ml), dec = __expf(m - mu), scl = __expf(Ml - mu);
                if (e2 == 0) *(f32x4*)(SCAL + u * 4) = (f32x4){m, dec, cs[i][0] + mu, 0.f};
                c0 = dec * c0 + scl * d[i][0]; c1 = dec * c1 + scl * d[i][1]; m = cs[i][0] + mu; } }
        *(f32x2*)(p.out + O_PC + (size_t)bh * 16384 + 2 * e2) = (f32x2){c0, c1};
        if (e2 == 0) p.out[O_PM + bh] = m;
        if (e2 < 64) { float n0 = 0.f, n1 = 0.f; m = 0.f;
            for (int jb = 0; jb < 33; jb += 11) { f32x2 d[11], cs[11];
#pragma unroll
                for (int i = 0; i < 11; ++i) { const int u = (b * 33 + jb + i) * 4 + h; d[i] = *(const f32x2*)(DN + u * 128 + 2 * e2); cs[i] = *(const f32x2*)(CSUM + 2 * u); }
#pragma unroll
                for (int i = 0; i < 11; ++i) { const int u = (b * 33 + jb + i) * 4 + h; *(f32x2*)(NS + u * 128 + 2 * e2) = (f32x2){n0, n1};
                    const float Ml = cs[i][1], mu = fmaxf(m, Ml), dec = __expf(m - mu), scl = __expf(Ml - mu);
                    n0 = dec * n0 + scl * d[i][0]; n1 = dec * n1 + scl * d[i][1]; m = cs[i][0] + mu; } }
            *(f32x2*)(p.out + O_PN + bh * 128 + 2 * e2) = (f32x2){n0, n1}; }
    }
}

__device__ __forceinline__ void unit_mlstm_b(const Params& p, LAS unsigned char* lds, int tid, int b, int j, int h) {
    const int lane = tid & 63, wave = __builtin_amdgcn_readfirstlane(tid >> 6), fr = lane & 15, fq = lane >> 4;
    LAS bf16* KMs = (LAS bf16*)lds; LAS bf16* VT = (LAS bf16*)(lds + 34816); LAS bf16* CSs = (LAS bf16*)(lds + 69632);
    LAS float* aA = (LAS float*)(lds + 104448); LAS float* bA = aA + 128; LAS float* mxA = bA + 128; LAS float* nsA = mxA + 128;
    unsigned char* ws = p.ws;
    const bf16* Z = (const bf16*)(ws + WS_Z); const bf16* QM = (const bf16*)(ws + WS_QM); const bf16* KM = (const bf16*)(ws + WS_KM); const bf16* CS = (const bf16*)(ws + WS_CS);
    const int u = (b * 33 + j) * 4 + h, R0 = b * 4096 + 128 * (j - 1);
    { const int row = tid >> 2, part = tid & 3;
#pragma unroll
      for (int i = 0; i < 4; ++i) { *(LAS v4u*)(KMs + row * 136 + 32 * part + 8 * i) = *(const v4u*)(KM + (size_t)(R0 + row) * 512 + 128 * h + 32 * part + 8 * i);
          *(LAS v4u*)(CSs + row * 136 + 32 * part + 8 * i) = *(const v4u*)(CS + (size_t)u * 16384 + row * 128 + 32 * part + 8 * i); } }
    { const int rg = tid >> 4, c8 = tid & 15; v4u raw[4];
#pragma unroll
      for (int r = 0; r < 4; ++r) raw[r] = *(const v4u*)(Z + (size_t)(R0 + 4 * rg + r) * ZW + ZC_VM + 128 * h + 8 * c8);
      store_vt(VT, 136, 8 * c8, 4 * rg, raw); }
    if (tid < 128) { const f32x4 tg = *(const f32x4*)((const float*)(ws + WS_TOKG) + ((size_t)(R0 + tid) * 4 + h) * 4); aA[tid] = tg[0]; bA[tid] = tg[1]; mxA[tid] = tg[2]; }
    else if (tid < 256) nsA[tid - 128] = ((const float*)(ws + WS_NS))[u * 128 + tid - 128];
    const float m_s = ((const float*)(ws + WS_SCAL))[u * 4];
    const int t = 16 * wave + fr, Rt = R0 + t;
    bf16x8 Qf[4]; v2u og[8];
#pragma unroll
    for (int kk = 0; kk < 4; ++kk) Qf[kk] = *(const bf16x8*)(QM + (size_t)Rt * 512 + 128 * h + 32 * kk + 8 * fq);
#pragma unroll
    for (int vt = 0; vt < 8; ++vt) og[vt] = *(const v2u*)(Z + (size_t)Rt * ZW + ZC_O + 128 * h + 16 * vt + 4 * fq);
    f32x4 gml[8];
#pragma unroll
    for (int vt = 0; vt < 8; ++vt) gml[vt] = *(const f32x4*)(p.in[I_GML] + 128 * h + 16 * vt + 4 * fq);
    __syncthreads();
    const float mu_t = fmaxf(m_s, mxA[t]), w_int = __expf(m_s - mu_t), m_t = bA[t] + mu_t;
    f32x4 oi[8], oe[8];
#pragma unroll
    for (int vt = 0; vt < 8; ++vt) { oi[vt] = (f32x4){0.f, 0.f, 0.f, 0.f}; oe[vt] = (f32x4){0.f, 0.f, 0.f, 0.f}; }
    float dsum = 0.f;
    const int npair = (wave >> 1) + 1;
    for (int pp = 0; pp < npair; ++pp) {
        f32x4 s0 = {0.f, 0.f, 0.f, 0.f}, s1 = {0.f, 0.f, 0.f, 0.f};
#pragma unroll
        for (int kk = 0; kk < 4; ++kk) { const bf16x8 a0 = *(const LAS bf16x8*)(KMs + (32 * pp + fr) * 136 + 32 * kk + 8 * fq), a1 = *(const LAS bf16x8*)(KMs + (32 * pp + 16 + fr) * 136 + 32 * kk + 8 * fq);
            s0 = MFMA16(a0, Qf[kk], s0); s1 = MFMA16(a1, Qf[kk], s1); }
        float pv[8];
#pragma unroll
        for (int r = 0; r < 4; ++r) { const int sa = 32 * pp + 4 * fq + r, sb = sa + 16;
            pv[r] = (sa <= t) ? s0[r] * __expf(aA[sa] - mu_t) : 0.f; pv[4 + r] = (sb <= t) ? s1[r] * __expf(aA[sb] - mu_t) : 0.f; dsum += pv[r] + pv[4 + r]; }
        const bf16x8 Pf = pack8(pv);
#pragma unroll
        for (int vt = 0; vt < 8; ++vt) { const LAS bf16* vp = VT + (16 * vt + fr) * 136 + 32 * pp + 4 * fq;
            oi[vt] = MFMA16(mk8(*(const LAS v2u*)vp, *(const LAS v2u*)(vp + 16)), Pf, oi[vt]); }
    }
#pragma unroll
    for (int kk = 0; kk < 4; ++kk)
#pragma unroll
        for (int vt = 0; vt < 8; ++vt) oe[vt] = MFMA16(*(const LAS bf16x8*)(CSs + (16 * vt + fr) * 136 + 32 * kk + 8 * fq), Qf[kk], oe[vt]);
    float nq = 0.f;
#pragma unroll
    for (int kk = 0; kk < 4; ++kk)
#pragma unroll
        for (int jx = 0; jx < 8; ++jx) nq += nsA[32 * kk + 8 * fq + jx] * bf2f((unsigned short)Qf[kk][jx]);
    nq = quad_sum(nq); dsum = quad_sum(dsum);
    const float den = dsum + w_int * nq, inv = 1.0f / fmaxf(fabsf(den), __expf(-m_t));
    float sum = 0.f;
#pragma unroll
    for (int vt = 0; vt < 8; ++vt) { const v2u raw = og[vt];
        const float op[4] = {bflo(raw.x), bfhi(raw.x), bflo(raw.y), bfhi(raw.y)};
#pragma unroll
        for (int r = 0; r < 4; ++r) { const float hv = (oi[vt][r] + w_int * oe[vt][r]) * inv * sigmoid_f(op[r]); oi[vt][r] = hv; sum += hv; } }
    const float mean = quad_sum(sum) * (1.0f / 128.0f); float q = 0.f;
#pragma unroll
    for (int vt = 0; vt < 8; ++vt) { oi[vt] = oi[vt] - mean; q += (oi[vt][0] * oi[vt][0] + oi[vt][1] * oi[vt][1]) + (oi[vt][2] * oi[vt][2] + oi[vt][3] * oi[vt][3]); }
    const float rstd = 1.0f / sqrtf(quad_sum(q) * (1.0f / 128.0f) + LN_EPS);
    bf16* yrow = (bf16*)(ws + WS_Y) + (size_t)Rt * 1024 + 512 + 128 * h;
#pragma unroll
    for (int vt = 0; vt < 8; ++vt) oi[vt] = oi[vt] * rstd * gml[vt];
#pragma unroll
    for (int vt = 0; vt < 8; ++vt) { const int v0 = 16 * vt + 4 * fq; v2u w; w.x = pk2(oi[vt][0], oi[vt][1]); w.y = pk2(oi[vt][2], oi[vt][3]); *(v2u*)(yrow + v0) = w; }
    __syncthreads();
}

__device__ __forceinline__ void ln_load_bf16(const bf16* xrow, int lane, f32x4 (&v)[4]) {
#pragma unroll
    for (int jx = 0; jx < 4; ++jx) { const v2u w = ((const v2u*)xrow)[lane + 64 * jx]; v[jx] = (f32x4){bflo(w.x), bfhi(w.x), bflo(w.y), bfhi(w.y)}; }
}
__device__ __forceinline__ void ln_rows(const bf16* x, float* of, bf16* ob, const float* g, const float* bta, const float* res, float* ofS, const float* sl0, int n0, const float* sl1, int n1, int tid) {
    const int lane = tid & 63, wave = __builtin_amdgcn_readfirstlane(tid >> 6);
    const int RS = gridDim.x * 8;
    f32x4 vn[4];
    { const int R = blockIdx.x * 8 + wave; if (R < R_SAMPLE) ln_load_bf16(x + (size_t)R * 1024, lane, vn); }
    for (int R = blockIdx.x * 8 + wave; R < MMAIN; R += RS) {
        f32x4 v[4]; float s = 0.f; f32x4* orow = nullptr;
        if (R < R_SAMPLE) { if (of) orow = (f32x4*)(of + (size_t)R * 1024) + lane;
#pragma unroll
            for (int jx = 0; jx < 4; ++jx) v[jx] = vn[jx];
            if (R + RS < R_SAMPLE) ln_load_bf16(x + (size_t)(R + RS) * 1024, lane, vn);
        } else { const size_t ro = (size_t)(R - R_SAMPLE) * 1024; const f32x4* xr = (const f32x4*)(res + ro) + lane; orow = (f32x4*)(ofS + ro) + lane;
#pragma unroll
            for (int jx = 0; jx < 4; ++jx) v[jx] = xr[64 * jx] * ALPHA;
            for (int sidx = 0; sidx < n0; ++sidx) { const f32x4* sr = (const f32x4*)(sl0 + (size_t)sidx * 1048576 + ro) + lane;
#pragma unroll
                for (int jx = 0; jx < 4; ++jx) v[jx] += sr[64 * jx]; }
            for (int sidx = 0; sidx < n1; ++sidx) { const f32x4* sr = (const f32x4*)(sl1 + (size_t)sidx * 1048576 + ro) + lane;
#pragma unroll
                for (int jx = 0; jx < 4; ++jx) v[jx] += sr[64 * jx]; }
        }
#pragma unroll
        for (int jx = 0; jx < 4; ++jx) s += (v[jx][0] + v[jx][1]) + (v[jx][2] + v[jx][3]);
        const float mean = wave_sum(s) * (1.0f / 1024.0f); float s2 = 0.f;
#pragma unroll
        for (int jx = 0; jx < 4; ++jx) { v[jx] = v[jx] - mean; s2 += (v[jx][0] * v[jx][0] + v[jx][1] * v[jx][1]) + (v[jx][2] * v[jx][2] + v[jx][3] * v[jx][3]); }
        const float rstd = 1.0f / sqrtf(wave_sum(s2) * (1.0f / 1024.0f) + LN_EPS);
#pragma unroll
        for (int jx = 0; jx < 4; ++jx) v[jx] = v[jx] * rstd * ((const f32x4*)g)[lane + 64 * jx] + ((const f32x4*)bta)[lane + 64 * jx];
#pragma unroll
        for (int jx = 0; jx < 4; ++jx) { const f32x4 y = v[jx];
            if (orow) orow[64 * jx] = y;
            if (ob) ((unsigned long long*)(ob + (size_t)R * 1024))[lane + 64 * jx] = (unsigned long long)pk2(y[0], y[1]) | ((unsigned long long)pk2(y[2], y[3]) << 32); }
    }
}

#define XB_TMO      128
#define XB_XCNT(j)  (256  + 64 * (j))
#define XB_XSUB(j)  (1280 + 64 * (j))
#define XB_XGEN(j)  (2304 + 64 * (j))
#define XB_TOP      3328
#define XB_TOPGEN   3392
#define XCD_BAR_WORDS 3456
#define XB_SPIN_CAP (1u << 18)

__device__ __forceinline__ unsigned xb_ld(unsigned* p)              { return __hip_atomic_load(p, __ATOMIC_RELAXED, __HIP_MEMORY_SCOPE_AGENT); }
__device__ __forceinline__ unsigned xb_add(unsigned* p, unsigned v) { return __hip_atomic_fetch_add(p, v, __ATOMIC_RELAXED, __HIP_MEMORY_SCOPE_AGENT); }
__device__ __forceinline__ unsigned xb_xcc_id() { return (unsigned)__builtin_amdgcn_s_getreg((3 << 11) | 20) & 0xFu; }
#define XB_SPIN(cond, bar) do { unsigned _sp = 0; while (cond) { __builtin_amdgcn_s_sleep(1); \
    if ((++_sp & 255u) == 0u) { if (xb_ld(&(bar)[XB_TMO])) break; if (_sp > XB_SPIN_CAP) { atomicAdd(&(bar)[XB_TMO], 1u); break; } } } } while (0)

struct XcdBarrier {
    unsigned* bar; unsigned x;
    volatile LAS unsigned* st;
};

__device__ __forceinline__ XcdBarrier xcd_barrier_post(unsigned* bar, volatile LAS unsigned* st) {
    XcdBarrier b; b.bar = bar; b.x = xb_xcc_id(); b.st = st;
    if (threadIdx.x == 0) (void)xb_add(&bar[XB_XCNT(b.x)], 1u);
    return b;
}
__device__ __forceinline__ void xcd_barrier_complete(unsigned* bar, unsigned x, unsigned& nloc, unsigned& nx) {
    const unsigned G = gridDim.x * gridDim.y * gridDim.z;
    unsigned sum, cnt, mine, sp = 0u;
    for (;;) {
        sum = 0u; cnt = 0u; mine = 0u;
#pragma unroll
        for (unsigned j = 0; j < 16; ++j) { const unsigned c = xb_ld(&bar[XB_XCNT(j)]); sum += c; cnt += (c > 0u) ? 1u : 0u; mine = (j == x) ? c : mine; }
        if (sum == G) break;
        __builtin_amdgcn_s_sleep(1);
        if ((++sp & 255u) == 0u) { if (xb_ld(&bar[XB_TMO])) break; if (sp > XB_SPIN_CAP) { atomicAdd(&bar[XB_TMO], 1u); break; } }
    }
    nloc = mine > 0u ? mine : 1u; nx = cnt > 0u ? cnt : 1u;
}

__device__ __forceinline__ void xcd_barrier(const XcdBarrier& b) {
    asm volatile("s_waitcnt vmcnt(0)" ::: "memory");
    __syncthreads();
    if (threadIdx.x == 0) {
        unsigned* bar = b.bar;
        __builtin_amdgcn_s_waitcnt(0);
        unsigned nloc = b.st[0], nx = b.st[1];
        if (nloc == 0u) { xcd_barrier_complete(bar, b.x, nloc, nx); b.st[0] = nloc; b.st[1] = nx; }
        const unsigned old = xb_add(&bar[XB_XSUB(b.x)], 1u);
        const unsigned gen = old / nloc;
        if (old + 1u == (gen + 1u) * nloc) {
            __builtin_amdgcn_fence(__ATOMIC_RELEASE, "agent");
            asm volatile("s_waitcnt vmcnt(0)" ::: "memory");
            const unsigned og = xb_add(&bar[XB_TOP], 1u);
            const unsigned tg = og / nx;
            if (og + 1u == (tg + 1u) * nx) xb_add(&bar[XB_TOPGEN], 1u);
            else XB_SPIN(xb_ld(&bar[XB_TOPGEN]) == tg, bar);
            __builtin_amdgcn_fence(__ATOMIC_ACQUIRE, "agent");
            xb_add(&bar[XB_XGEN(b.x)], 1u);
            asm volatile("s_waitcnt vmcnt(0)" ::: "memory");
        } else {
            XB_SPIN(xb_ld(&bar[XB_XGEN(b.x)]) == gen, bar);
            __builtin_amdgcn_fence(__ATOMIC_ACQUIRE, "agent");
            asm volatile("s_waitcnt vmcnt(0)" ::: "memory");
        }
    }
    __syncthreads();
}

constexpr int NU_MA = 528, NU_AP = 1024, NU_MS = 32, NU_AS = 128;
constexpr int NU_P2 = NU_MA + NU_AP + NU_MS + NU_AS;
constexpr int PROBE_SYNCS = 0; constexpr unsigned PROBE_REP = 0u;
__global__ void __launch_bounds__(NTHR, 2) hymba_fwd(Params p) {
    extern __shared__ __attribute__((aligned(16))) unsigned char lds_raw[];
    LAS unsigned char* lds = (LAS unsigned char*)lds_raw;
    cg::grid_group grid = cg::this_grid();
    const int tid = threadIdx.x;
    unsigned char* ws = p.ws;
    const int lo = p.ph_lo, hi = p.ph_hi;
    volatile LAS unsigned* MISC = (volatile LAS unsigned*)(lds + 131072);
    if (tid < 32) MISC[tid] = 0u;
    __syncthreads();
    XcdBarrier bar = xcd_barrier_post((unsigned*)ws, MISC + 8);
    if (lo < 0) grid.sync();
#define IN(k) (lo <= (k) && (k) < hi)
#define REP(k) for (int rep_ = 0; rep_ < (((PROBE_REP >> (k)) & 1u) ? 2 : 1); ++rep_, (((PROBE_REP >> (k)) & 1u) && rep_ < 2 ? xcd_barrier(bar) : (void)0))
#define SEAM(k) do { if (IN(k) && IN((k) + 1)) xcd_barrier(bar); } while (0)
    REP(0) if (IN(0)) p0_prologue(p, lds, tid);
    SEAM(0);
    REP(1) if (IN(1)) {
        pg8::Gemm g{(const pg8::bf16_t*)(ws + WS_XB), (const pg8::bf16_t*)(ws + WS_WIN), MROWS, ZW, 1024}; pg8::StaticOrder S; S.init(MROWS, ZW, (int)gridDim.x, (int)blockIdx.x, 1024);
        pg8::EpiStoreBf16 E{(pg8::bf16_t*)(ws + WS_Z), ZW};
        pg8::gemm_phase<pg8::EpiStoreBf16, pg8::StaticOrder, true, true>(lds, g, S, E);
    }
    SEAM(1);
    REP(2) if (IN(2)) {
        for (int u = blockIdx.x; u < NU_P2; u += gridDim.x) {
            int r = u; int tid = threadIdx.x; asm volatile("" : "+v"(tid));
            if (r < NU_MA) { unit_mlstm_a<false>(p, lds, tid, r / 132, (r / 4) % 33, r & 3); continue; } r -= NU_MA;
            if (r < NU_AP) { unit_attn_prompt(p, lds, tid, r >> 8, 1 + ((r >> 3) & 31), r & 7); continue; } r -= NU_AP;
            if (r < NU_MS) { unit_mlstm_a<true>(p, lds, tid, r >> 2, 0, r & 3); continue; } r -= NU_MS;
            unit_attn_sample(p, lds, tid, r);
        }
        p2_copies(p, tid);
    }
    SEAM(2);
    REP(3) if (IN(3)) p3_scan(p, tid);
    SEAM(3);
    REP(4) if (IN(4)) { for (int u = blockIdx.x; u < 768; u += gridDim.x) { int tid2 = threadIdx.x; asm volatile("" : "+v"(tid2));
            if (u < 512) unit_mlstm_b(p, lds, tid2, u >> 7, 1 + ((u >> 2) & 31), u & 3); else unit_mlstm_sample(p, lds, tid2, (u - 512) >> 2, u & 3); } }
    SEAM(4);
    REP(5) if (IN(5)) {
        pg8::Gemm g{(const pg8::bf16_t*)(ws + WS_Y), (const pg8::bf16_t*)(ws + WS_WOUT), MMAIN, 1024, 1024}; pg8::TailOrder<4> S; S.init(1024, (int)gridDim.x, (int)blockIdx.x, 1024);
        typedef pg8::EpiResSlab<false, 4, 256, (long)(WS_SLABB / 4), (long)(WS_SLABB / 4)> Epi5; Epi5 E{(const void*)p.in[I_XP], (pg8::bf16_t*)(ws + WS_T1), (float*)ws};
        pg8::gemm_phase<Epi5, pg8::TailOrder<4>, true, true, true>(lds, g, S, E);
    }
    SEAM(5);
    if (IN(6)) ln_rows((const bf16*)(ws + WS_T1), nullptr, (bf16*)(ws + WS_X1B), p.in[I_LN1G], p.in[I_LN1B], p.in[I_XS], (float*)(ws + WS_X1S), (const float*)(ws + WS_SLABB), 4, nullptr, 0, tid);
    SEAM(6);
    REP(7) if (IN(7)) {
        pg8::Gemm g{(const pg8::bf16_t*)(ws + WS_X1B), (const pg8::bf16_t*)(ws + WS_WGU), MMAIN, 2 * DFF, 1024}; pg8::StaticOrder S; S.init(MMAIN, 2 * DFF, (int)gridDim.x, (int)blockIdx.x, 1024);
        pg8::EpiSwiGLU E{(pg8::bf16_t*)(ws + WS_H), DFF};
        pg8::gemm_phase<pg8::EpiSwiGLU, pg8::StaticOrder, true, true>(lds, g, S, E);
    }
    SEAM(7);
    REP(8) if (IN(8)) {
        pg8::Gemm g{(const pg8::bf16_t*)(ws + WS_H), (const pg8::bf16_t*)(ws + WS_WDN), MMAIN, 1024, DFF}; pg8::TailOrder<11> S; S.init(1024, (int)gridDim.x, (int)blockIdx.x, DFF);
        typedef pg8::EpiResSlab<true, 8, 256, (long)(WS_SLABA / 4), (long)(WS_SLABB / 4)> Epi8; Epi8 E{(const void*)(ws + WS_X1B), (pg8::bf16_t*)(ws + WS_T2B), (float*)ws};
        pg8::gemm_phase<Epi8, pg8::TailOrder<11>, true, true, true>(lds, g, S, E);
    }
    SEAM(8);
    if (IN(9)) ln_rows((const bf16*)(ws + WS_T2B), p.out, nullptr, p.in[I_LN2G], p.in[I_LN2B], (const float*)(ws + WS_X1S), p.out + (size_t)R_SAMPLE * 1024, (const float*)(ws + WS_SLABA), 8, (const float*)(ws + WS_SLABB), 3, tid);
    for (int i = 0; i < PROBE_SYNCS; ++i) xcd_barrier(bar);
#undef IN
#undef SEAM
}

#ifndef MK_MULTI
#define MK_MULTI 0
#endif
extern "C" void kernel_launch(void* const* d_in, const int* in_sizes, int n_in, void* d_out, int out_size, void* d_ws, size_t ws_size, hipStream_t stream) {
    static int grid = 0;
    if (grid == 0) {
        if (n_in != 27 || out_size != (int)O_END || ws_size < WS_END) { fprintf(stderr, "kernel_launch: unexpected sizes n_in %d out %d ws %zu\n", n_in, out_size, ws_size); grid = -1; return; }
        int dev = 0, cus = 0, per_cu = 0;
        if (hipGetDevice(&dev) != hipSuccess || hipDeviceGetAttribute(&cus, hipDeviceAttributeMultiprocessorCount, dev) != hipSuccess) { grid = -1; return; }
        if (hipFuncSetAttribute((const void*)hymba_fwd, hipFuncAttributeMaxDynamicSharedMemorySize, LDS_BYTES) != hipSuccess) { fprintf(stderr, "kernel_launch: hipFuncSetAttribute failed\n"); grid = -1; return; }
        if (hipOccupancyMaxActiveBlocksPerMultiprocessor(&per_cu, (const void*)hymba_fwd, NTHR, LDS_BYTES) != hipSuccess || per_cu < 1) { fprintf(stderr, "kernel_launch: occupancy query says %d blocks per CU\n", per_cu); (void)hipGetLastError(); grid = -1; return; }
        grid = cus;
    }
    if (grid < 0) return;
    if (hipMemsetAsync(d_ws, 0, 16384, stream) != hipSuccess) { fprintf(stderr, "kernel_launch: memset failed\n"); return; }
    Params a{};
    for (int i = 0; i < 27; ++i) a.in[i] = (const float*)d_in[i];
    a.out = (float*)d_out; a.ws = (unsigned char*)d_ws;
#if MK_MULTI
    for (int k = 0; k < 10; ++k) { a.ph_lo = k; a.ph_hi = k + 1; hipLaunchKernelGGL(hymba_fwd, dim3(grid), dim3(NTHR), LDS_BYTES, stream, a); }
#else
    a.ph_lo = 0; a.ph_hi = 10;
    void* args[] = {&a};
    hipError_t e = hipLaunchCooperativeKernel((const void*)hymba_fwd, dim3(grid), dim3(NTHR), args, LDS_BYTES, stream);
    if (e != hipSuccess) fprintf(stderr, "cooperative launch failed: %s (grid %d)\n", hipGetErrorString(e), grid);
#endif
}
```

Before: 725.1 us.

## Defer weight transposes into GEMM tail idle slots and simplify several epilogues

Result: no change. 720.9 us (-0.6%).

```diff
diff --git a/kernel.hip b/kernel.hip
--- a/kernel.hip
+++ b/kernel.hip
@@ -91,7 +91,6 @@
         const int col0 = u.pn * BM + wc * 32 + 4 * fq;
         if (u.pm < 64) {
             const size_t t0 = (size_t)(u.pm * BM) * ld;
-            f32x4 t[2][2][4][2];
 #pragma unroll
             for (int ai = 0; ai < 2; ++ai)
 #pragma unroll
@@ -102,17 +101,8 @@
                         for (int n = 0; n < 2; ++n) { const size_t o = t0 + (size_t)r * ld + col0 + bj * HALF + n * 16; f32x4 bv;
                             if (BASE_BF16) { const u32x2v w = *(const u32x2v*)((const bf16_t*)base + o); bv = (f32x4){__uint_as_float(w.x << 16), __uint_as_float(w.x & 0xffff0000u), __uint_as_float(w.y << 16), __uint_as_float(w.y & 0xffff0000u)}; }
                             else bv = *(const f32x4*)((const float*)base + o);
-                            t[ai][bj][m][n] = bv * alpha + acc[ai][bj][m][n]; } }
-            asm volatile("s_waitcnt vmcnt(0)" ::: "memory");
-#pragma unroll
-            for (int ai = 0; ai < 2; ++ai)
-#pragma unroll
-                for (int m = 0; m < 4; ++m) { const int r = ai * HALF + wr * 64 + m * 16 + fr;
-#pragma unroll
-                    for (int bj = 0; bj < 2; ++bj)
-#pragma unroll
-                        for (int n = 0; n < 2; ++n) { const size_t o = t0 + (size_t)r * ld + col0 + bj * HALF + n * 16;
-                            u32x2v ow; ow.x = cvt_pk_bf16(t[ai][bj][m][n][0], t[ai][bj][m][n][1]); ow.y = cvt_pk_bf16(t[ai][bj][m][n][2], t[ai][bj][m][n][3]); *(u32x2v*)(out + o) = ow; } }
+                            const f32x4 t = bv * alpha + acc[ai][bj][m][n];
+                            u32x2v ow; ow.x = cvt_pk_bf16(t[0], t[1]); ow.y = cvt_pk_bf16(t[2], t[3]); *(u32x2v*)(out + o) = ow; } }
         } else {
             const int sp = u.koff / KPER;
             float* ot = wsf + (sp < NS0 ? OFF0 + (long)sp * 1048576 : OFF1 + (long)(sp - NS0) * 1048576) + (long)((u.pm - 64) * BM) * ld;
@@ -328,6 +318,24 @@
     float exm = __shfl_up(pc, 1); if (lane == 0) exm = -INFINITY;
     mx[0] = fmaxf(exm, aa[0]); mx[1] = fmaxf(mx[0], aa[1]);
 }
+constexpr int P0_I_IN = 16 * 72, P0_I_OUT = 16 * 32, P0_I_G = 16 * 88, P0_I_D = 44 * 32, P0_I_M = 32;
+constexpr int P0_NIT = P0_I_IN + P0_I_OUT + 2 * P0_I_G + P0_I_D + 2 * P0_I_M;
+__device__ __forceinline__ void p0_items(const Params& p, LAS unsigned char* lds, int tid, int lo, int hi, int gw, int NGW) {
+    const int lane = tid & 63, wave = __builtin_amdgcn_readfirstlane(tid >> 6);
+    LAS float* scr = (LAS float*)(lds + wave * 16384);
+    unsigned char* ws = p.ws;
+    constexpr int I_IN = P0_I_IN, I_OUT = P0_I_OUT, I_G = P0_I_G, I_D = P0_I_D, I_M = P0_I_M;
+    for (int it = lo + gw; it < hi; it += NGW) {
+        int r = it;
+        if (r < I_IN) { const int kb = r / 72, nb = r % 72; tr_item(p.in[I_WIN], INW, 64 * kb, 32 * nb, (bf16*)(ws + WS_WIN), 32 * nb, 1024, scr, lane); continue; } r -= I_IN;
+        if (r < I_OUT) { const int kb = r / 32, nb = r % 32; tr_item(p.in[I_WOUT], 1024, 64 * kb, 32 * nb, (bf16*)(ws + WS_WOUT), 32 * nb, 1024, scr, lane); continue; } r -= I_OUT;
+        if (r < I_G) { const int kb = r / 88, nb = r % 88, n0 = 32 * nb; tr_item(p.in[I_WGATE], DFF, 64 * kb, n0, (bf16*)(ws + WS_WGU), (n0 >> 7) * 256 + (n0 & 127), 1024, scr, lane); continue; } r -= I_G;
+        if (r < I_G) { const int kb = r / 88, nb = r % 88, n0 = 32 * nb; tr_item(p.in[I_WUP], DFF, 64 * kb, n0, (bf16*)(ws + WS_WGU), (n0 >> 7) * 256 + 128 + (n0 & 127), 1024, scr, lane); continue; } r -= I_G;
+        if (r < I_D) { const int kb = r / 32, nb = r % 32; tr_item(p.in[I_WDOWN], 1024, 64 * kb, 32 * nb, (bf16*)(ws + WS_WDN), 32 * nb, DFF, scr, lane); continue; } r -= I_D;
+        if (r < I_M) { const int h = r >> 3, kb = (r >> 2) & 1, nb = r & 3; tr_item(p.in[I_WMQ] + h * 16384, 128, 64 * kb, 32 * nb, (bf16*)(ws + WS_WMQ) + h * 16384, 32 * nb, 128, scr, lane); continue; } r -= I_M;
+        { const int h = r >> 3, kb = (r >> 2) & 1, nb = r & 3; tr_item(p.in[I_WMK] + h * 16384, 128, 64 * kb, 32 * nb, (bf16*)(ws + WS_WMK) + h * 16384, 32 * nb, 128, scr, lane); }
+    }
+}
 __device__ __forceinline__ void p0_load_row(const Params& p, int R, int lane, f32x4 (&v)[4]) {
     const float* src = nullptr;
     if (R < R_SAMPLE) src = p.in[I_XP] + (size_t)R * 1024;
@@ -380,18 +388,7 @@
             R = Rn;
         }
     }
-    constexpr int I_IN = 16 * 72, I_OUT = 16 * 32, I_G = 16 * 88, I_D = 44 * 32, I_M = 32;
-    constexpr int NIT = I_IN + I_OUT + 2 * I_G + I_D + 2 * I_M;
-    for (int it = gw; it < NIT; it += NGW) {
-        int r = it;
-        if (r < I_IN) { const int kb = r / 72, nb = r % 72; tr_item(p.in[I_WIN], INW, 64 * kb, 32 * nb, (bf16*)(ws + WS_WIN), 32 * nb, 1024, scr, lane); continue; } r -= I_IN;
-        if (r < I_OUT) { const int kb = r / 32, nb = r % 32; tr_item(p.in[I_WOUT], 1024, 64 * kb, 32 * nb, (bf16*)(ws + WS_WOUT), 32 * nb, 1024, scr, lane); continue; } r -= I_OUT;
-        if (r < I_G) { const int kb = r / 88, nb = r % 88, n0 = 32 * nb; tr_item(p.in[I_WGATE], DFF, 64 * kb, n0, (bf16*)(ws + WS_WGU), (n0 >> 7) * 256 + (n0 & 127), 1024, scr, lane); continue; } r -= I_G;
-        if (r < I_G) { const int kb = r / 88, nb = r % 88, n0 = 32 * nb; tr_item(p.in[I_WUP], DFF, 64 * kb, n0, (bf16*)(ws + WS_WGU), (n0 >> 7) * 256 + 128 + (n0 & 127), 1024, scr, lane); continue; } r -= I_G;
-        if (r < I_D) { const int kb = r / 32, nb = r % 32; tr_item(p.in[I_WDOWN], 1024, 64 * kb, 32 * nb, (bf16*)(ws + WS_WDN), 32 * nb, DFF, scr, lane); continue; } r -= I_D;
-        if (r < I_M) { const int h = r >> 3, kb = (r >> 2) & 1, nb = r & 3; tr_item(p.in[I_WMQ] + h * 16384, 128, 64 * kb, 32 * nb, (bf16*)(ws + WS_WMQ) + h * 16384, 32 * nb, 128, scr, lane); continue; } r -= I_M;
-        { const int h = r >> 3, kb = (r >> 2) & 1, nb = r & 3; tr_item(p.in[I_WMK] + h * 16384, 128, 64 * kb, 32 * nb, (bf16*)(ws + WS_WMK) + h * 16384, 32 * nb, 128, scr, lane); }
-    }
+    p0_items(p, lds, tid, 0, P0_I_IN, gw, NGW);
 }
 
 __device__ __forceinline__ void chunk_scan(const float* gates, const float* b_i, const float* b_f, int b, int j, int h, int lane, float (&bb)[2], float (&aa)[2], float (&mx)[2]) {
@@ -511,9 +508,6 @@
 
 __device__ __forceinline__ void attn_core(const LAS bf16* Ks, int ksd, const LAS bf16* VT, int vsd, int p0, int qi, int smin, const bf16x8 (&Qf)[2], float slope, float sink,
                                           const float* g_attn_h, bf16* yrow, bool store, int fr, int fq) {
-    f32x4 gat[4];
-#pragma unroll
-    for (int dt = 0; dt < 4; ++dt) gat[dt] = *(const f32x4*)(g_attn_h + 16 * dt + 4 * fq);
     float sc[5][8]; float mxv = -INFINITY;
 #pragma unroll
     for (int pi = 0; pi < 5; ++pi) { const int pp = p0 + pi; f32x4 s0 = {0.f, 0.f, 0.f, 0.f}, s1 = {0.f, 0.f, 0.f, 0.f};
@@ -548,9 +542,8 @@
     const float rstd = 1.0f / sqrtf(quad_sum(q) * (1.0f / 64.0f) + LN_EPS);
     if (store) {
 #pragma unroll
-        for (int dt = 0; dt < 4; ++dt) o[dt] = o[dt] * rstd * gat[dt];
-#pragma unroll
-        for (int dt = 0; dt < 4; ++dt) { const int d0 = 16 * dt + 4 * fq; v2u w; w.x = pk2(o[dt][0], o[dt][1]); w.y = pk2(o[dt][2], o[dt][3]); *(v2u*)(yrow + d0) = w; }
+        for (int dt = 0; dt < 4; ++dt) { const int d0 = 16 * dt + 4 * fq; const f32x4 g = *(const f32x4*)(g_attn_h + d0); const f32x4 y = o[dt] * rstd * g;
+            v2u w; w.x = pk2(y[0], y[1]); w.y = pk2(y[2], y[3]); *(v2u*)(yrow + d0) = w; }
     }
 }
 __device__ __forceinline__ void unit_attn_prompt(const Params& p, LAS unsigned char* lds, int tid, int b, int blk, int head) {
@@ -600,23 +593,20 @@
     __syncthreads();
 }
 
-__device__ __forceinline__ void unit_mlstm_sample(const Params& p, LAS unsigned char* lds, int tid, int n0, int h) {
+__device__ __forceinline__ void unit_mlstm_sample(const Params& p, LAS unsigned char* lds, int tid, int n, int h) {
     const int lane = tid & 63, wave = __builtin_amdgcn_readfirstlane(tid >> 6);
-    constexpr int PST = 5504;
-#define SB_PTRS(pp) LAS float* ca = (LAS float*)lds + (pp) * PST; LAS float* qs = ca + 1024; LAS float* ks = qs + 1024; LAS float* vs = ks + 1024; LAS float* hs = vs + 1024; LAS float* sm = hs + 1024; \
-    LAS float* s_li = sm, *s_lf = sm + 8, *s_ga = sm + 16, *s_mu = sm + 24, *s_wi = sm + 32, *s_mt = sm + 40, *s_wk = sm + 48, *s_nq = sm + 56, *s_Sd = sm + 64, *s_sc = sm + 128, *s_raw = sm + 136; \
-    (void)ca; (void)qs; (void)ks; (void)vs; (void)hs; (void)s_li; (void)s_lf; (void)s_ga; (void)s_mu; (void)s_wi; (void)s_mt; (void)s_wk; (void)s_nq; (void)s_Sd; (void)s_sc; (void)s_raw;
+    LAS float* ca = (LAS float*)lds; LAS float* qs = ca + 1024; LAS float* ks = qs + 1024; LAS float* vs = ks + 1024; LAS float* hs = vs + 1024;
+    LAS float* sm = hs + 1024;
+    LAS float* s_li = sm, *s_lf = sm + 8, *s_ga = sm + 16, *s_mu = sm + 24, *s_wi = sm + 32, *s_mt = sm + 40, *s_wk = sm + 48, *s_nq = sm + 56, *s_Sd = sm + 64, *s_sc = sm + 128, *s_raw = sm + 136;
     const bf16* Z = (const bf16*)(p.ws + WS_Z); const float* gates = (const float*)(p.ws + WS_GATES);
+    const int R0 = R_SAMPLE + 8 * n, nh = n * 4 + h;
     const int vv = tid >> 2, part = tid & 3;
-    float C[2][32]; float og0[2], og1[2];
-#pragma unroll
-    for (int pp = 0; pp < 2; ++pp) { const int n = n0 + 64 * pp, nh = n * 4 + h, R0 = R_SAMPLE + 8 * n;
-        const float* cp = p.in[I_SC] + ((size_t)nh * 128 + vv) * 128 + 32 * part;
-#pragma unroll
-        for (int i = 0; i < 8; ++i) { const f32x4 c4 = *(const f32x4*)(cp + 4 * i); C[pp][4 * i] = c4[0]; C[pp][4 * i + 1] = c4[1]; C[pp][4 * i + 2] = c4[2]; C[pp][4 * i + 3] = c4[3]; }
-        og0[pp] = bf2f(Z[(size_t)(R0 + 2 * part) * ZW + ZC_O + 128 * h + vv]); og1[pp] = bf2f(Z[(size_t)(R0 + 2 * part + 1) * ZW + ZC_O + 128 * h + vv]); }
-#pragma unroll
-    for (int pp = 0; pp < 2; ++pp) { SB_PTRS(pp) const int n = n0 + 64 * pp, nh = n * 4 + h, R0 = R_SAMPLE + 8 * n;
+    float C[32];
+    {   const float* cp = p.in[I_SC] + ((size_t)nh * 128 + vv) * 128 + 32 * part;
+#pragma unroll
+        for (int i = 0; i < 8; ++i) { const f32x4 c4 = *(const f32x4*)(cp + 4 * i); C[4 * i] = c4[0]; C[4 * i + 1] = c4[1]; C[4 * i + 2] = c4[2]; C[4 * i + 3] = c4[3]; } }
+    const float og0 = bf2f(Z[(size_t)(R0 + 2 * part) * ZW + ZC_O + 128 * h + vv]), og1 = bf2f(Z[(size_t)(R0 + 2 * part + 1) * ZW + ZC_O + 128 * h + vv]);
+    {
         const int l = tid >> 6, cc = tid & 63; const size_t o = (size_t)(R0 + l) * 512 + 128 * h + 2 * cc;
         const unsigned qw = *(const unsigned*)((const bf16*)(p.ws + WS_QM) + o), kw = *(const unsigned*)((const bf16*)(p.ws + WS_KM) + o);
         const unsigned vw = *(const unsigned*)(Z + (size_t)(R0 + l) * ZW + ZC_VM + 128 * h + 2 * cc);
@@ -626,39 +616,35 @@
         if (tid < 8) { const float* g = gates + (size_t)(R0 + tid) * 8; s_li[tid] = g[h] + p.in[I_BI][h]; s_lf[tid] = logsig_f(g[4 + h] + p.in[I_BF][h]); }
     }
     __syncthreads();
-    if (tid < 16) {
-        const int pp = tid >> 3, l8 = tid & 7; SB_PTRS(pp) const int nh = (n0 + 64 * pp) * 4 + h;
+    if (tid < 8) {
         const float m_s = p.in[I_SM][nh]; float bsum = 0.f, mxr = -INFINITY, a = 0.f;
-        for (int l = 0; l <= l8; ++l) { bsum += s_lf[l]; a = s_li[l] - bsum; mxr = fmaxf(mxr, a); }
-        const float mu = fmaxf(m_s, mxr), mu_last = __shfl(mu, 8 * pp + 7), mt = bsum + mu;
-        s_ga[l8] = a; s_mu[l8] = mu; s_wi[l8] = __expf(m_s - mu); s_mt[l8] = mt; s_wk[l8] = __expf(a - mu_last);
-        if (l8 == 7) { s_sc[0] = __expf(m_s - mu_last); p.out[O_SM + nh] = mt; }
+        for (int l = 0; l <= tid; ++l) { bsum += s_lf[l]; a = s_li[l] - bsum; mxr = fmaxf(mxr, a); }
+        const float mu = fmaxf(m_s, mxr), mu_last = __shfl(mu, 7), mt = bsum + mu;
+        s_ga[tid] = a; s_mu[tid] = mu; s_wi[tid] = __expf(m_s - mu); s_mt[tid] = mt; s_wk[tid] = __expf(a - mu_last);
+        if (tid == 7) { s_sc[0] = __expf(m_s - mu_last); p.out[O_SM + nh] = mt; }
     }
     if (tid >= 64 && tid < 64 + 288) {
-        const int id2 = (tid - 64) >> 1, pq = tid & 1, pp = id2 >= 72 ? 1 : 0, id = id2 - 72 * pp; SB_PTRS(pp)
-        const LAS float* ap = qs + (id < 64 ? (id >> 3) : (id - 64)) * 128 + 64 * pq; const LAS float* bp = (id < 64 ? ks + (id & 7) * 128 : ca) + 64 * pq;
+        const int id = (tid - 64) >> 2, pq = tid & 3; const LAS float* ap = qs + (id < 64 ? (id >> 3) : (id - 64)) * 128 + 32 * pq; const LAS float* bp = (id < 64 ? ks + (id & 7) * 128 : ca) + 32 * pq;
         float dot = 0.f;
 #pragma unroll
-        for (int k = 0; k < 64; ++k) dot += ap[k] * bp[k];
-        dot += __shfl_xor(dot, 1);
+        for (int k = 0; k < 32; ++k) dot += ap[k] * bp[k];
+        dot += __shfl_xor(dot, 1); dot += __shfl_xor(dot, 2);
         if (pq == 0) s_raw[id] = dot; }
     __syncthreads();
-    if (tid < 144) { const int pp = tid >= 72 ? 1 : 0, r = tid - 72 * pp; SB_PTRS(pp)
-        if (r < 64) { const int t = r >> 3, s2 = r & 7; s_Sd[r] = (s2 <= t) ? s_raw[r] * __expf(s_ga[s2] - s_mu[t]) : 0.f; }
-        else s_nq[r - 64] = s_raw[r]; }
-    __syncthreads();
-#pragma unroll
-    for (int pp = 0; pp < 2; ++pp) { SB_PTRS(pp) const int nh = (n0 + 64 * pp) * 4 + h; const float decay = s_sc[0];
+    if (tid < 64) { const int t = tid >> 3, s2 = tid & 7; s_Sd[tid] = (s2 <= t) ? s_raw[tid] * __expf(s_ga[s2] - s_mu[t]) : 0.f; }
+    else if (tid < 72) s_nq[tid - 64] = s_raw[tid];
+    __syncthreads();
+    {   const float decay = s_sc[0];
 #pragma unroll
         for (int t = 0; t < 8; ++t) { float s = 0.f;
 #pragma unroll
-            for (int k = 0; k < 32; ++k) s += C[pp][k] * qs[t * 128 + 32 * part + k];
+            for (int k = 0; k < 32; ++k) s += C[k] * qs[t * 128 + 32 * part + k];
             s += __shfl_xor(s, 1); s += __shfl_xor(s, 2);
             if ((t >> 1) == part) { float num = s_wi[t] * s, den = s_wi[t] * s_nq[t];
 #pragma unroll
                 for (int s2 = 0; s2 < 8; ++s2) { const float w = s_Sd[t * 8 + s2]; num += w * vs[s2 * 128 + vv]; den += w; }
                 const float hval = num / fmaxf(fabsf(den), __expf(-s_mt[t]));
-                hs[t * 128 + vv] = sigmoid_f((t & 1) ? og1[pp] : og0[pp]) * hval; } }
+                hs[t * 128 + vv] = sigmoid_f((t & 1) ? og1 : og0) * hval; } }
         float wv[8];
 #pragma unroll
         for (int s2 = 0; s2 < 8; ++s2) wv[s2] = s_wk[s2] * vs[s2 * 128 + vv];
@@ -666,7 +652,7 @@
 #pragma unroll
         for (int i = 0; i < 8; ++i) { f32x4 o4;
 #pragma unroll
-            for (int e = 0; e < 4; ++e) { float acc = decay * C[pp][4 * i + e];
+            for (int e = 0; e < 4; ++e) { float acc = decay * C[4 * i + e];
 #pragma unroll
                 for (int s2 = 0; s2 < 8; ++s2) acc += wv[s2] * ks[s2 * 128 + 32 * part + 4 * i + e];
                 o4[e] = acc; }
@@ -677,8 +663,7 @@
             p.out[O_SN + (size_t)nh * 128 + tid] = acc; }
     }
     __syncthreads();
-#pragma unroll
-    for (int pp = 0; pp < 2; ++pp) { SB_PTRS(pp) const int R0 = R_SAMPLE + 8 * (n0 + 64 * pp);
+    {
         const int t = wave; const float v0 = hs[t * 128 + 2 * lane], v1 = hs[t * 128 + 2 * lane + 1];
         const float mean = wave_sum(v0 + v1) * (1.0f / 128.0f); const float d0 = v0 - mean, d1 = v1 - mean;
         const float rstd = 1.0f / sqrtf(wave_sum(d0 * d0 + d1 * d1) * (1.0f / 128.0f) + LN_EPS);
@@ -686,32 +671,28 @@
         *(unsigned*)((bf16*)(p.ws + WS_Y) + (size_t)(R0 + t) * 1024 + 512 + 128 * h + 2 * lane) = pk2(d0 * rstd * g[0], d1 * rstd * g[1]);
     }
     __syncthreads();
-#undef SB_PTRS
 }
 
 __device__ __forceinline__ void p2_copies(const Params& p, int tid) {
     const bf16* Z = (const bf16*)(p.ws + WS_Z); float* out = p.out;
     const int gt = blockIdx.x * NTHR + tid, GS = gridDim.x * NTHR;
     constexpr int NA = 2 * 128 * 3840;
-    for (int i0 = gt; i0 < NA; i0 += 4 * GS) { f32x4 v[4]; size_t dst[4];
-#pragma unroll
-        for (int k = 0; k < 4; ++k) { const int i = i0 + k * GS; if (i < NA) { const int which = i >= NA / 2, r = i - which * (NA / 2), n = r / 3840, o4 = r - n * 3840;
-            v[k] = *(const f32x4*)(p.in[which ? I_CV : I_CK] + (size_t)n * 16384 + 1024 + 4 * o4); dst[k] = (which ? O_SV : O_SK) + (size_t)n * 16384 + 4 * o4; } }
-#pragma unroll
-        for (int k = 0; k < 4; ++k) if (i0 + k * GS < NA) *(f32x4*)(out + dst[k]) = v[k]; }
+#pragma unroll 4
+    for (int i = gt; i < NA; i += GS) { const int which = i >= NA / 2, r = i - which * (NA / 2), n = r / 3840, o4 = r - n * 3840;
+        const f32x4 v = *(const f32x4*)(p.in[which ? I_CV : I_CK] + (size_t)n * 16384 + 1024 + 4 * o4);
+        *(f32x4*)(out + (which ? O_SV : O_SK) + (size_t)n * 16384 + 4 * o4) = v; }
     constexpr int B0 = 2 * 16384, B1 = B0 + 1536, B2 = B1 + 2 * 32768, NBq = B2 + 49152;
-    for (int i0 = gt; i0 < NBq; i0 += 2 * GS) { v2u raw[2]; size_t dstv[2];
-#pragma unroll
-        for (int k = 0; k < 2; ++k) { const int i = i0 + k * GS; if (i < NBq) {
-            int row, col; size_t dst;
-            if (i < B0) { const int which = i >= 16384, r = i & 16383, b = r >> 12, w = (r >> 5) & 127, c4 = r & 31; row = b * 4096 + 3968 + w; col = (which ? ZC_V : ZC_K) + 4 * c4; dst = (which ? O_PV : O_PK) + (size_t)r * 4; }
-            else if (i < B1) { const int r = i - B0, b = r / 384, rr = (r / 128) % 3, c4 = r & 127; row = b * 4096 + 4093 + rr; col = ZC_C + 4 * c4; dst = O_PCONV + (size_t)r * 4; }
-            else if (i < B2) { const int r0 = i - B1, which = r0 >= 32768, r = r0 & 32767, n = r >> 8, w = (r >> 5) & 7, c4 = r & 31; row = R_SAMPLE + 8 * n + w; col = (which ? ZC_V : ZC_K) + 4 * c4;
-                dst = (which ? O_SV : O_SK) + (size_t)n * 16384 + (size_t)(120 + w) * 128 + 4 * c4; }
-            else { const int r = i - B2, n = r / 384, rr = (r / 128) % 3, c4 = r & 127; row = R_SAMPLE + 8 * n + 5 + rr; col = ZC_C + 4 * c4; dst = O_SCONV + (size_t)r * 4; }
-            raw[k] = *(const v2u*)(Z + (size_t)row * ZW + col); dstv[k] = dst; } }
-#pragma unroll
-        for (int k = 0; k < 2; ++k) if (i0 + k * GS < NBq) *(f32x4*)(out + dstv[k]) = (f32x4){bflo(raw[k].x), bfhi(raw[k].x), bflo(raw[k].y), bfhi(raw[k].y)}; }
+#pragma unroll 4
+    for (int i = gt; i < NBq; i += GS) {
+        int row, col; size_t dst;
+        if (i < B0) { const int which = i >= 16384, r = i & 16383, b = r >> 12, w = (r >> 5) & 127, c4 = r & 31; row = b * 4096 + 3968 + w; col = (which ? ZC_V : ZC_K) + 4 * c4; dst = (which ? O_PV : O_PK) + (size_t)r * 4; }
+        else if (i < B1) { const int r = i - B0, b = r / 384, rr = (r / 128) % 3, c4 = r & 127; row = b * 4096 + 4093 + rr; col = ZC_C + 4 * c4; dst = O_PCONV + (size_t)r * 4; }
+        else if (i < B2) { const int r0 = i - B1, which = r0 >= 32768, r = r0 & 32767, n = r >> 8, w = (r >> 5) & 7, c4 = r & 31; row = R_SAMPLE + 8 * n + w; col = (which ? ZC_V : ZC_K) + 4 * c4;
+            dst = (which ? O_SV : O_SK) + (size_t)n * 16384 + (size_t)(120 + w) * 128 + 4 * c4; }
+        else { const int r = i - B2, n = r / 384, rr = (r / 128) % 3, c4 = r & 127; row = R_SAMPLE + 8 * n + 5 + rr; col = ZC_C + 4 * c4; dst = O_SCONV + (size_t)r * 4; }
+        const v2u raw = *(const v2u*)(Z + (size_t)row * ZW + col);
+        *(f32x4*)(out + dst) = (f32x4){bflo(raw.x), bfhi(raw.x), bflo(raw.y), bfhi(raw.y)};
+    }
 }
 
 __device__ __forceinline__ void p3_scan(const Params& p, int tid) {
@@ -766,9 +747,6 @@
     for (int kk = 0; kk < 4; ++kk) Qf[kk] = *(const bf16x8*)(QM + (size_t)Rt * 512 + 128 * h + 32 * kk + 8 * fq);
 #pragma unroll
     for (int vt = 0; vt < 8; ++vt) og[vt] = *(const v2u*)(Z + (size_t)Rt * ZW + ZC_O + 128 * h + 16 * vt + 4 * fq);
-    f32x4 gml[8];
-#pragma unroll
-    for (int vt = 0; vt < 8; ++vt) gml[vt] = *(const f32x4*)(p.in[I_GML] + 128 * h + 16 * vt + 4 * fq);
     __syncthreads();
     const float mu_t = fmaxf(m_s, mxA[t]), w_int = __expf(m_s - mu_t), m_t = bA[t] + mu_t;
     f32x4 oi[8], oe[8];
@@ -813,9 +791,8 @@
     const float rstd = 1.0f / sqrtf(quad_sum(q) * (1.0f / 128.0f) + LN_EPS);
     bf16* yrow = (bf16*)(ws + WS_Y) + (size_t)Rt * 1024 + 512 + 128 * h;
 #pragma unroll
-    for (int vt = 0; vt < 8; ++vt) oi[vt] = oi[vt] * rstd * gml[vt];
-#pragma unroll
-    for (int vt = 0; vt < 8; ++vt) { const int v0 = 16 * vt + 4 * fq; v2u w; w.x = pk2(oi[vt][0], oi[vt][1]); w.y = pk2(oi[vt][2], oi[vt][3]); *(v2u*)(yrow + v0) = w; }
+    for (int vt = 0; vt < 8; ++vt) { const int v0 = 16 * vt + 4 * fq; const f32x4 g = *(const f32x4*)(p.in[I_GML] + 128 * h + v0); const f32x4 y = oi[vt] * rstd * g;
+        v2u w; w.x = pk2(y[0], y[1]); w.y = pk2(y[2], y[3]); *(v2u*)(yrow + v0) = w; }
     __syncthreads();
 }
 
@@ -851,9 +828,7 @@
         for (int jx = 0; jx < 4; ++jx) { v[jx] = v[jx] - mean; s2 += (v[jx][0] * v[jx][0] + v[jx][1] * v[jx][1]) + (v[jx][2] * v[jx][2] + v[jx][3] * v[jx][3]); }
         const float rstd = 1.0f / sqrtf(wave_sum(s2) * (1.0f / 1024.0f) + LN_EPS);
 #pragma unroll
-        for (int jx = 0; jx < 4; ++jx) v[jx] = v[jx] * rstd * ((const f32x4*)g)[lane + 64 * jx] + ((const f32x4*)bta)[lane + 64 * jx];
-#pragma unroll
-        for (int jx = 0; jx < 4; ++jx) { const f32x4 y = v[jx];
+        for (int jx = 0; jx < 4; ++jx) { const f32x4 y = v[jx] * rstd * ((const f32x4*)g)[lane + 64 * jx] + ((const f32x4*)bta)[lane + 64 * jx];
             if (orow) orow[64 * jx] = y;
             if (ob) ((unsigned long long*)(ob + (size_t)R * 1024))[lane + 64 * jx] = (unsigned long long)pk2(y[0], y[1]) | ((unsigned long long)pk2(y[2], y[3]) << 32); }
     }
@@ -951,6 +926,12 @@
         pg8::Gemm g{(const pg8::bf16_t*)(ws + WS_XB), (const pg8::bf16_t*)(ws + WS_WIN), MROWS, ZW, 1024}; pg8::StaticOrder S; S.init(MROWS, ZW, (int)gridDim.x, (int)blockIdx.x, 1024);
         pg8::EpiStoreBf16 E{(pg8::bf16_t*)(ws + WS_Z), ZW};
         pg8::gemm_phase<pg8::EpiStoreBf16, pg8::StaticOrder, true, true>(lds, g, S, E);
+        {
+            const int G = (int)gridDim.x, c = (int)blockIdx.x, nwg = (MROWS / 256) * (ZW / 256), nmax = (nwg + G - 1) / G, mine = nwg > c ? (nwg - c + G - 1) / G : 0;
+            const int first = nwg - (nmax - 1) * G;
+            const int nidle = (first >= G || first < 0) ? G : G - first, rank = (first >= G || first < 0) ? c : c - first;
+            if (mine < nmax || nidle == G) { int tid3 = threadIdx.x; asm volatile("" : "+v"(tid3)); p0_items(p, lds, tid3, P0_I_IN, P0_NIT, rank * 8 + (tid3 >> 6), nidle * 8); }
+        }
     }
     SEAM(1);
     REP(2) if (IN(2)) {
@@ -966,7 +947,7 @@
     SEAM(2);
     REP(3) if (IN(3)) p3_scan(p, tid);
     SEAM(3);
-    REP(4) if (IN(4)) { for (int u = blockIdx.x; u < 768; u += gridDim.x) { int tid2 = threadIdx.x; asm volatile("" : "+v"(tid2));
+    REP(4) if (IN(4)) { for (int u = blockIdx.x; u < 1024; u += gridDim.x) { int tid2 = threadIdx.x; asm volatile("" : "+v"(tid2));
             if (u < 512) unit_mlstm_b(p, lds, tid2, u >> 7, 1 + ((u >> 2) & 31), u & 3); else unit_mlstm_sample(p, lds, tid2, (u - 512) >> 2, u & 3); } }
     SEAM(4);
     REP(5) if (IN(5)) {
```
